# Kernel tuning notes

Measured on AMD Instinct MI355X. Metric: run time of the kernel, lower is better.

Reference implementation:

```python
"""One inference step of a 2-layer hybrid decoder trunk built from Hymba-style parallel head groups.

Each layer: x <- LayerNorm(alpha * x + W_out [SSD | MLA | GDN](x)), alpha = (2*DEPTH)**0.25.
One combined input projection feeds three parallel head groups that read the same normalised input:
  SSD : Mamba-2 state-space duality mixer, 16 heads x 64, 2 B/C groups, state 128, causal conv 4
  MLA : multi-head latent attention, 8 heads, kv latent 256, q rank 384, decoupled rotary key 32
  GDN : gated DeltaNet, 4 heads x 128, short causal conv 4 on q/k/v, per-head decay
Every branch output is multiplied by SiLU of its own projected gate path (SSD/GDN: gated RMSNorm),
the three outputs are concatenated (width 2048) into one output projection.

Inputs
  x_prompt        (BATCH, SEQ, D_MODEL)          positions 0..SEQ-1
  x_sample        (DEC_BATCH, DEC_SEQ, D_MODEL)  positions PAST_LEN..PAST_LEN+DEC_SEQ-1
  cache_kv_latent (DEPTH, N_PHYS, PAGE_SIZE, MLA_KV_RANK)  paged MLA latent rows
  cache_k_rope    (DEPTH, N_PHYS, PAGE_SIZE, MLA_ROPE)     paged rotated decoupled keys
  state_ssd_conv  (DEPTH, DEC_BATCH, CONV_WIDTH-1, SSD_CONV_DIM)
  state_ssd       (DEPTH, DEC_BATCH, SSD_HEADS, SSD_HEAD_DIM, SSD_STATE)
  state_gdn_conv  (DEPTH, DEC_BATCH, CONV_WIDTH-1, GDN_CONV_DIM)
  state_gdn       (DEPTH, DEC_BATCH, GDN_HEADS, GDN_HEAD_DIM, GDN_HEAD_DIM)
  page_table      (DEC_BATCH, N_PAGES) int32, N_PAGES = PAST_LEN // PAGE_SIZE
  followed by the shared weights.
Output tuple (14 arrays)
  y_prompt (BATCH, SEQ, D_MODEL), y_sample (DEC_BATCH, DEC_SEQ, D_MODEL),
  prompt group: kv_latent rows (DEPTH, BATCH, SEQ, MLA_KV_RANK), k_rope rows (DEPTH, BATCH, SEQ, MLA_ROPE),
                ssd_conv (DEPTH, BATCH, CONV_WIDTH-1, SSD_CONV_DIM), ssd (DEPTH, BATCH, SSD_HEADS, SSD_HEAD_DIM, SSD_STATE),
                gdn_conv (DEPTH, BATCH, CONV_WIDTH-1, GDN_CONV_DIM), gdn (DEPTH, BATCH, GDN_HEADS, GDN_HEAD_DIM, GDN_HEAD_DIM)
  sample group: the same six with BATCH -> DEC_BATCH and SEQ -> DEC_SEQ.
"""
import math
import jax
import jax.numpy as jnp
from jax import lax
import numpy as np

D_MODEL = 1024
BATCH = 8
SEQ = 2048
DEPTH = 2
DEC_BATCH = 32
DEC_SEQ = 4
PAST_LEN = 16384
PAGE_SIZE = 128

CONV_WIDTH = 4
SSD_HEADS = 16
SSD_HEAD_DIM = 64
SSD_WIDTH = SSD_HEADS * SSD_HEAD_DIM
SSD_GROUPS = 2
SSD_STATE = 128
SSD_CONV_DIM = SSD_WIDTH + 2 * SSD_GROUPS * SSD_STATE
SSD_CHUNK = 128
MLA_HEADS = 8
MLA_NOPE = 64
MLA_ROPE = 32
MLA_V = 64
MLA_WIDTH = MLA_HEADS * MLA_V
MLA_Q_RANK = 384
MLA_KV_RANK = 256
MLA_SCALE = (MLA_NOPE + MLA_ROPE) ** -0.5
ROPE_THETA = 10000.0
Q_BLOCK = 128
GDN_HEADS = 4
GDN_HEAD_DIM = 128
GDN_WIDTH = GDN_HEADS * GDN_HEAD_DIM
GDN_CONV_DIM = 3 * GDN_WIDTH
GDN_CHUNK = 64

MIX_WIDTH = SSD_WIDTH + MLA_WIDTH + GDN_WIDTH
IN_SIZES = (SSD_WIDTH, SSD_CONV_DIM, SSD_HEADS,
            MLA_Q_RANK, MLA_KV_RANK, MLA_ROPE, MLA_WIDTH,
            GDN_CONV_DIM, GDN_WIDTH, GDN_HEADS, GDN_HEADS)
IN_WIDTH = sum(IN_SIZES)
IN_OFFSETS = tuple(int(o) for o in np.cumsum(IN_SIZES)[:-1])

DEEPNORM_ALPHA = (2 * DEPTH) ** 0.25
DEEPNORM_BETA = (8 * DEPTH) ** -0.25
LN_EPS = 1e-5
RMS_EPS = 1e-6
L2_EPS = 1e-6


def layer_norm(x, g, b):
    xf = x.astype(jnp.float32)
    mu = jnp.mean(xf, -1, keepdims=True)
    var = jnp.mean(jnp.square(xf - mu), -1, keepdims=True)
    return ((xf - mu) * lax.rsqrt(var + LN_EPS) * g + b).astype(x.dtype)


def rms_norm(x, g):
    xf = x.astype(jnp.float32)
    return (xf * lax.rsqrt(jnp.mean(xf * xf, -1, keepdims=True) + RMS_EPS) * g).astype(x.dtype)


def l2_normalize(x):
    return x * lax.rsqrt(jnp.sum(x * x, -1, keepdims=True) + L2_EPS)


def causal_conv(x, prev, w):
    xp = jnp.concatenate([prev.astype(x.dtype), x], axis=1)
    y = lax.conv_general_dilated(xp, w[:, None, :].astype(x.dtype), (1,), 'VALID',
                                 dimension_numbers=('NWC', 'WIO', 'NWC'),
                                 feature_group_count=x.shape[-1])
    return y, xp[:, xp.shape[1] - (CONV_WIDTH - 1):]


def rope(x, pos):
    half = x.shape[-1] // 2
    inv = ROPE_THETA ** (-jnp.arange(half, dtype=jnp.float32) / half)
    ang = pos.astype(jnp.float32)[:, None] * inv[None, :]
    cos, sin = jnp.cos(ang)[:, None, :], jnp.sin(ang)[:, None, :]
    xf = x.astype(jnp.float32)
    x1, x2 = xf[..., :half], xf[..., half:]
    return jnp.concatenate([x1 * cos - x2 * sin, x2 * cos + x1 * sin], -1).astype(x.dtype)


def chunk_len(t, c):
    return c if t % c == 0 else t


def to_chunks(a, L):
    b, t = a.shape[:2]
    return jnp.moveaxis(a.reshape(b, t // L, L, *a.shape[2:]), 1, 0)


def from_chunks(a):
    nc, b, L = a.shape[:3]
    return jnp.moveaxis(a, 0, 1).reshape(b, nc * L, *a.shape[3:])


def ssd_scan(x, dt, a, bm, cm, h0):
    '''Mamba-2 SSD, chunked; exact per-token recurrence h_t = exp(dt_t a) h_{t-1} + dt_t x_t B_t^T, y_t = h_t C_t.
    x (B,T,H,P), dt (B,T,H), a (H,), bm/cm (B,T,H,N), h0 (B,H,P,N); float32.'''
    L = chunk_len(x.shape[1], SSD_CHUNK)
    causal = jnp.tril(jnp.ones((L, L), bool))

    def step(h, inp):
        xc, dtc, bc, cc = inp
        acum = jnp.cumsum(dtc * a, axis=1)
        seg = acum[:, :, None, :] - acum[:, None, :, :]
        decay = jnp.exp(jnp.where(causal[None, :, :, None], seg, -jnp.inf))
        xdt = xc * dtc[..., None]
        scores = jnp.einsum('bthn,bshn->btsh', cc, bc) * decay
        y_in = jnp.einsum('btsh,bshp->bthp', scores, xdt)
        y_st = jnp.einsum('bthn,bhpn->bthp', cc, h) * jnp.exp(acum)[..., None]
        last = acum[:, -1]
        wdec = jnp.exp(last[:, None, :] - acum)
        h_new = h * jnp.exp(last)[:, :, None, None] + jnp.einsum('bshn,bshp->bhpn', bc * wdec[..., None], xdt)
        return h_new, y_in + y_st

    h_fin, ys = lax.scan(step, h0, (to_chunks(x, L), to_chunks(dt, L), to_chunks(bm, L), to_chunks(cm, L)))
    return from_chunks(ys), h_fin


def gdn_scan(q, k, v, g, beta, s0):
    '''Gated delta rule, chunked (WY form); exact per-token recurrence
    S_t = exp(g_t) (S_{t-1} - beta_t k_t k_t^T S_{t-1}) + beta_t k_t v_t^T, o_t = S_t^T q_t.
    q,k,v (B,T,H,D), g/beta (B,T,H), s0 (B,H,Dk,Dv); float32.'''
    L = chunk_len(q.shape[1], GDN_CHUNK)
    incl = jnp.tril(jnp.ones((L, L), bool))
    strict = jnp.tril(jnp.ones((L, L), bool), -1)
    eye = jnp.eye(L, dtype=jnp.float32)

    def step(s, inp):
        qc, kc, vc, gc, bc = inp
        gcum = jnp.cumsum(gc, axis=1)
        gh = jnp.swapaxes(gcum, 1, 2)
        diff = gh[..., :, None] - gh[..., None, :]
        dec = jnp.exp(jnp.where(incl, diff, -jnp.inf))
        kb = kc * bc[..., None]
        amat = jnp.where(strict, jnp.einsum('bthd,bshd->bhts', kb, kc) * dec, 0.0)
        tmat = lax.linalg.triangular_solve(amat + eye, jnp.broadcast_to(eye, amat.shape),
                                           left_side=True, lower=True)
        u = jnp.einsum('bhts,bshe->bthe', tmat, vc * bc[..., None])
        w = jnp.einsum('bhts,bshd->bthd', tmat, kb * jnp.exp(gcum)[..., None])
        v_new = u - jnp.einsum('bthd,bhde->bthe', w, s)
        attn = jnp.where(incl, jnp.einsum('bthd,bshd->bhts', qc, kc) * dec, 0.0)
        o = (jnp.einsum('bthd,bhde->bthe', qc * jnp.exp(gcum)[..., None], s)
             + jnp.einsum('bhts,bshe->bthe', attn, v_new))
        last = gcum[:, -1]
        kd = kc * jnp.exp(last[:, None, :] - gcum)[..., None]
        s_new = s * jnp.exp(last)[..., None, None] + jnp.einsum('bshd,bshe->bhde', kd, v_new)
        return s_new, o

    s_fin, os_ = lax.scan(step, s0, (to_chunks(q, L), to_chunks(k, L), to_chunks(v, L),
                                     to_chunks(g, L), to_chunks(beta, L)))
    return from_chunks(os_), s_fin


def mla_attention(q_lat, q_rope, kv_lat, k_rope, q_pos):
    '''Causal latent attention. q_lat (B,T,H,R), q_rope (B,T,H,Dr), kv_lat (B,S,R), k_rope (B,S,Dr),
    key positions 0..S-1, query positions q_pos (T,). Returns latent outputs (B,T,H,R).'''
    nt = q_lat.shape[1]
    k_pos = jnp.arange(kv_lat.shape[1])

    def attend(blk):
        ql, qr, qp = blk
        s = (jnp.einsum('bthr,bsr->bhts', ql, kv_lat)
             + jnp.einsum('bthd,bsd->bhts', qr, k_rope)).astype(jnp.float32) * MLA_SCALE
        s = jnp.where(k_pos[None, :] <= qp[:, None], s, -jnp.inf)
        p = jax.nn.softmax(s, axis=-1).astype(kv_lat.dtype)
        return jnp.einsum('bhts,bsr->bthr', p, kv_lat)

    if nt > Q_BLOCK and nt % Q_BLOCK == 0:
        blocks = (to_chunks(q_lat, Q_BLOCK), to_chunks(q_rope, Q_BLOCK), q_pos.reshape(nt // Q_BLOCK, Q_BLOCK))
        return from_chunks(lax.map(attend, blocks))
    return attend((q_lat, q_rope, q_pos))


def mixer_layer(x, pos, past_lat, past_rope, ssd_conv_prev, ssd_prev, gdn_conv_prev, gdn_prev,
                w_in, ssd_conv_w, ssd_conv_b, ssd_dt_bias, ssd_a_log, ssd_d, ssd_norm_w,
                mla_q_norm_w, mla_w_uq, mla_kv_norm_w, mla_w_uk, mla_w_uv,
                gdn_conv_w, gdn_dt_bias, gdn_a_log, gdn_norm_w, w_out, ln_g, ln_b):
    nb, nt, _ = x.shape
    f32 = jnp.float32
    proj = x @ w_in
    (ssd_z, ssd_xbc, ssd_dt, mla_cq, mla_ckv, mla_kr, mla_gate,
     gdn_qkv, gdn_z, gdn_b, gdn_a) = jnp.split(proj, IN_OFFSETS, axis=-1)

    xbc, ssd_conv_new = causal_conv(ssd_xbc, ssd_conv_prev, ssd_conv_w)
    xbc = jax.nn.silu(xbc + ssd_conv_b)
    xs, bs, cs = jnp.split(xbc, (SSD_WIDTH, SSD_WIDTH + SSD_GROUPS * SSD_STATE), axis=-1)
    xh = xs.reshape(nb, nt, SSD_HEADS, SSD_HEAD_DIM).astype(f32)
    rep = SSD_HEADS // SSD_GROUPS
    bh = jnp.repeat(bs.reshape(nb, nt, SSD_GROUPS, SSD_STATE).astype(f32), rep, axis=2)
    ch = jnp.repeat(cs.reshape(nb, nt, SSD_GROUPS, SSD_STATE).astype(f32), rep, axis=2)
    dt = jax.nn.softplus(ssd_dt.astype(f32) + ssd_dt_bias)
    a = -jnp.exp(ssd_a_log.astype(f32))
    y, ssd_new = ssd_scan(xh, dt, a, bh, ch, ssd_prev.astype(f32))
    y = y + ssd_d.astype(f32)[:, None] * xh
    y = (y.reshape(nb, nt, SSD_WIDTH) * jax.nn.silu(ssd_z.astype(f32))).reshape(nb, nt, SSD_GROUPS, -1)
    y_ssd = rms_norm(y, ssd_norm_w.reshape(SSD_GROUPS, -1)).reshape(nb, nt, SSD_WIDTH).astype(x.dtype)

    cq = rms_norm(mla_cq, mla_q_norm_w)
    q = (cq @ mla_w_uq).reshape(nb, nt, MLA_HEADS, MLA_NOPE + MLA_ROPE)
    q_nope, q_rope = q[..., :MLA_NOPE], rope(q[..., MLA_NOPE:], pos)
    ckv = rms_norm(mla_ckv, mla_kv_norm_w)
    kr = rope(mla_kr[:, :, None, :], pos)[:, :, 0]
    q_lat = jnp.einsum('bthd,rhd->bthr', q_nope, mla_w_uk)
    keys_lat = jnp.concatenate([past_lat.astype(x.dtype), ckv], axis=1)
    keys_rope = jnp.concatenate([past_rope.astype(x.dtype), kr], axis=1)
    o_lat = mla_attention(q_lat, q_rope, keys_lat, keys_rope, pos)
    o = jnp.einsum('bthr,rhd->bthd', o_lat, mla_w_uv).reshape(nb, nt, MLA_WIDTH)
    y_mla = o * jax.nn.silu(mla_gate)

    qkv, gdn_conv_new = causal_conv(gdn_qkv, gdn_conv_prev, gdn_conv_w)
    qkv = jax.nn.silu(qkv).astype(f32).reshape(nb, nt, 3, GDN_HEADS, GDN_HEAD_DIM)
    gq = l2_normalize(qkv[:, :, 0]) * GDN_HEAD_DIM ** -0.5
    gk = l2_normalize(qkv[:, :, 1])
    gv = qkv[:, :, 2]
    beta = jax.nn.sigmoid(gdn_b.astype(f32))
    g = -jnp.exp(gdn_a_log.astype(f32)) * jax.nn.softplus(gdn_a.astype(f32) + gdn_dt_bias)
    go, gdn_new = gdn_scan(gq, gk, gv, g, beta, gdn_prev.astype(f32))
    go = rms_norm(go, gdn_norm_w) * jax.nn.silu(gdn_z.astype(f32).reshape(nb, nt, GDN_HEADS, GDN_HEAD_DIM))
    y_gdn = go.reshape(nb, nt, GDN_WIDTH).astype(x.dtype)

    mix = jnp.concatenate([y_ssd, y_mla, y_gdn], axis=-1)
    x_new = layer_norm(DEEPNORM_ALPHA * x + mix @ w_out, ln_g, ln_b)
    return x_new, (ckv, kr, ssd_conv_new, ssd_new.astype(x.dtype), gdn_conv_new, gdn_new.astype(x.dtype))


def trunk(x, pos, past_lat, past_rope, ssd_conv, ssd_state, gdn_conv, gdn_state,
          emb_ln_g, emb_ln_b, layer_weights):
    h = layer_norm(x, emb_ln_g, emb_ln_b)
    new = []
    for l in range(DEPTH):
        h, st = mixer_layer(h, pos, past_lat[l], past_rope[l], ssd_conv[l], ssd_state[l],
                            gdn_conv[l], gdn_state[l], *[w[l] for w in layer_weights])
        new.append(st)
    return h, tuple(jnp.stack(s) for s in zip(*new))


def setup_inputs(seed: int = 0) -> dict:
    key = jax.random.key(seed)
    ks = list(jax.random.split(key, 32))
    f32 = jnp.float32

    def nrm(i, shape, scale):
        return jax.random.normal(ks[i], shape, f32) * scale

    def gain(i, n):
        return 1.0 + nrm(i, (DEPTH, n), 0.02)

    def dt_bias(i, n):
        dt = jnp.exp(jax.random.uniform(ks[i], (DEPTH, n), f32, math.log(1e-3), math.log(1e-1)))
        return dt + jnp.log(-jnp.expm1(-dt))

    def a_log(i, n):
        return jnp.log(jax.random.uniform(ks[i], (DEPTH, n), f32, 1.0, 16.0))

    n_pages = PAST_LEN // PAGE_SIZE
    n_used = DEC_BATCH * n_pages
    n_phys = n_used + max(1, n_used // 4)
    page_table = jax.random.permutation(ks[0], n_phys)[:n_used].reshape(DEC_BATCH, n_pages).astype(jnp.int32)
    return {
        'x_prompt': nrm(1, (BATCH, SEQ, D_MODEL), 1.0),
        'x_sample': nrm(2, (DEC_BATCH, DEC_SEQ, D_MODEL), 1.0),
        'cache_kv_latent': nrm(3, (DEPTH, n_phys, PAGE_SIZE, MLA_KV_RANK), 1.0),
        'cache_k_rope': nrm(4, (DEPTH, n_phys, PAGE_SIZE, MLA_ROPE), 1.0),
        'state_ssd_conv': nrm(5, (DEPTH, DEC_BATCH, CONV_WIDTH - 1, SSD_CONV_DIM), 1.0),
        'state_ssd': nrm(6, (DEPTH, DEC_BATCH, SSD_HEADS, SSD_HEAD_DIM, SSD_STATE), 0.1),
        'state_gdn_conv': nrm(7, (DEPTH, DEC_BATCH, CONV_WIDTH - 1, GDN_CONV_DIM), 1.0),
        'state_gdn': nrm(8, (DEPTH, DEC_BATCH, GDN_HEADS, GDN_HEAD_DIM, GDN_HEAD_DIM), 0.1),
        'page_table': page_table,
        'emb_ln_g': 1.0 + nrm(9, (D_MODEL,), 0.02),
        'emb_ln_b': nrm(10, (D_MODEL,), 0.02),
        'w_in': nrm(11, (DEPTH, D_MODEL, IN_WIDTH), D_MODEL ** -0.5),
        'ssd_conv_w': nrm(12, (DEPTH, CONV_WIDTH, SSD_CONV_DIM), CONV_WIDTH ** -0.5),
        'ssd_conv_b': nrm(13, (DEPTH, SSD_CONV_DIM), 0.02),
        'ssd_dt_bias': dt_bias(14, SSD_HEADS),
        'ssd_a_log': a_log(15, SSD_HEADS),
        'ssd_d': gain(16, SSD_HEADS),
        'ssd_norm_w': gain(17, SSD_WIDTH),
        'mla_q_norm_w': gain(18, MLA_Q_RANK),
        'mla_w_uq': nrm(19, (DEPTH, MLA_Q_RANK, MLA_HEADS * (MLA_NOPE + MLA_ROPE)), MLA_Q_RANK ** -0.5),
        'mla_kv_norm_w': gain(20, MLA_KV_RANK),
        'mla_w_uk': nrm(21, (DEPTH, MLA_KV_RANK, MLA_HEADS, MLA_NOPE), MLA_KV_RANK ** -0.5),
        'mla_w_uv': nrm(22, (DEPTH, MLA_KV_RANK, MLA_HEADS, MLA_V), MLA_KV_RANK ** -0.5),
        'gdn_conv_w': nrm(23, (DEPTH, CONV_WIDTH, GDN_CONV_DIM), CONV_WIDTH ** -0.5),
        'gdn_dt_bias': dt_bias(24, GDN_HEADS),
        'gdn_a_log': a_log(25, GDN_HEADS),
        'gdn_norm_w': gain(26, GDN_HEAD_DIM),
        'w_out': nrm(27, (DEPTH, MIX_WIDTH, D_MODEL), DEEPNORM_BETA * MIX_WIDTH ** -0.5),
        'ln_g': gain(28, D_MODEL),
        'ln_b': nrm(29, (DEPTH, D_MODEL), 0.02),
    }


def reference(x_prompt, x_sample, cache_kv_latent, cache_k_rope, state_ssd_conv, state_ssd,
              state_gdn_conv, state_gdn, page_table, emb_ln_g, emb_ln_b, w_in, ssd_conv_w, ssd_conv_b,
              ssd_dt_bias, ssd_a_log, ssd_d, ssd_norm_w, mla_q_norm_w, mla_w_uq, mla_kv_norm_w,
              mla_w_uk, mla_w_uv, gdn_conv_w, gdn_dt_bias, gdn_a_log, gdn_norm_w, w_out, ln_g, ln_b):
    layer_weights = (w_in, ssd_conv_w, ssd_conv_b, ssd_dt_bias, ssd_a_log, ssd_d, ssd_norm_w,
                     mla_q_norm_w, mla_w_uq, mla_kv_norm_w, mla_w_uk, mla_w_uv,
                     gdn_conv_w, gdn_dt_bias, gdn_a_log, gdn_norm_w, w_out, ln_g, ln_b)
    dtype = x_prompt.dtype

    bp, tp, _ = x_prompt.shape
    pos_p = jnp.arange(tp)
    y_prompt, (p_lat, p_rope, p_ssd_conv, p_ssd, p_gdn_conv, p_gdn) = trunk(
        x_prompt, pos_p,
        jnp.zeros((DEPTH, bp, 0, MLA_KV_RANK), dtype), jnp.zeros((DEPTH, bp, 0, MLA_ROPE), dtype),
        jnp.zeros((DEPTH, bp, CONV_WIDTH - 1, SSD_CONV_DIM), dtype),
        jnp.zeros((DEPTH, bp, SSD_HEADS, SSD_HEAD_DIM, SSD_STATE), dtype),
        jnp.zeros((DEPTH, bp, CONV_WIDTH - 1, GDN_CONV_DIM), dtype),
        jnp.zeros((DEPTH, bp, GDN_HEADS, GDN_HEAD_DIM, GDN_HEAD_DIM), dtype),
        emb_ln_g, emb_ln_b, layer_weights)

    bs, ts, _ = x_sample.shape
    past_len = page_table.shape[1] * PAGE_SIZE
    pos_s = past_len + jnp.arange(ts)
    past_lat = [cache_kv_latent[l][page_table].reshape(bs, past_len, MLA_KV_RANK) for l in range(DEPTH)]
    past_rope = [cache_k_rope[l][page_table].reshape(bs, past_len, MLA_ROPE) for l in range(DEPTH)]
    y_sample, (s_lat, s_rope, s_ssd_conv, s_ssd, s_gdn_conv, s_gdn) = trunk(
        x_sample, pos_s, past_lat, past_rope, state_ssd_conv, state_ssd, state_gdn_conv, state_gdn,
        emb_ln_g, emb_ln_b, layer_weights)

    return (y_prompt, y_sample, p_lat, p_rope, p_ssd_conv, p_ssd, p_gdn_conv, p_gdn,
            s_lat, s_rope, s_ssd_conv, s_ssd, s_gdn_conv, s_gdn)
```

## Files before the change

### kernel.hip

```cpp
#include <hip/hip_runtime.h>
#include <cstdio>
#include <cstdint>

#define LAS __attribute__((address_space(3)))
#define GAS __attribute__((address_space(1)))
typedef unsigned short bf16;
typedef short bf16x8 __attribute__((ext_vector_type(8)));
typedef short bf16x4 __attribute__((ext_vector_type(4)));
typedef float f32x4 __attribute__((ext_vector_type(4)));
typedef float f32x2 __attribute__((ext_vector_type(2)));
typedef float f32x16 __attribute__((ext_vector_type(16)));
typedef unsigned u32x4 __attribute__((ext_vector_type(4)));
typedef unsigned u32x2 __attribute__((ext_vector_type(2)));

namespace pg8 {
#define PG8_LAS __attribute__((address_space(3)))
typedef unsigned short bf16_t;
constexpr int BM = 256, BK = 64, HALF = 128, HTB = HALF * BK * 2, STAGE_BYTES = 8 * HTB, NXCD = 8, WGM = 8;
__host__ __device__ __forceinline__ int lds_byte(int r, int c) { const int st = (r >> 4) * 2 + (c >> 5), rr = r & 15, cc = c & 31, ob = rr * 64 + cc * 2; return st * 1024 + (ob ^ (((ob >> 9) & 1) << 5)); }
__host__ __device__ __forceinline__ void stage_rc(int b, int& R, int& C) { const int st = b / 1024, sb = b % 1024, swz = sb ^ (((sb >> 9) & 1) << 5); R = (st >> 1) * 16 + swz / 64; C = (st & 1) * 32 + (swz % 64) / 2; }
__host__ __device__ __forceinline__ int perm32(int rho) { const int n = rho >> 4, i = rho & 15; return 8 * (i >> 2) + 4 * n + (i & 3); }
struct Unit { int pm, pn; };
struct Gemm { const bf16_t* A; const bf16_t* Bt; int M, N, K, lda, ldb; };
struct StaticOrder {
    int nM, nN, nwg, G, c;
    __host__ __device__ void init(int M, int N, int G_, int c_) { nM = M / BM; nN = N / BM; nwg = nM * nN; G = G_; c = c_; }
    __host__ __device__ bool next(int i, Unit& u) const {
        const long L = (long)i * G + c; if (L >= nwg) return false;
        int wgid = (int)L; { const int q = nwg / NXCD, r = nwg % NXCD, xcd = wgid % NXCD, off = wgid / NXCD; wgid = (xcd < r ? xcd * (q + 1) : r * (q + 1) + (xcd - r) * q) + off; }
        const int nig = WGM * nN, gid = wgid / nig, fm = gid * WGM, gsz = (nM - fm) < WGM ? (nM - fm) : WGM;
        u.pm = fm + ((wgid % nig) % gsz); u.pn = (wgid % nig) / gsz; return true;
    }
    __device__ __forceinline__ void a_ready(const Unit&) const {}
    __device__ __forceinline__ void done(const Unit&) const {}
};
__device__ __forceinline__ unsigned cvt_pk_bf16(float lo, float hi) { unsigned r; asm volatile("v_cvt_pk_bf16_f32 %0, %1, %2" : "=v"(r) : "v"(lo), "v"(hi)); return r; }
struct EpiBf16 {
    static constexpr bool PERM = true, AFTER_DRAIN = false;
    bf16_t* O; int ldc; int remap;
    __device__ __forceinline__ void operator()(const f32x4 (&acc)[2][2][4][2], const Unit& u, int wr, int wc, int fr, int fq) const {
        const int row0 = u.pm * BM + wr * 64 + fr, colb = u.pn * BM + wc * 32 + 8 * fq;
#pragma unroll
        for (int ai = 0; ai < 2; ++ai)
#pragma unroll
            for (int m = 0; m < 4; ++m) { bf16_t* rowp = O + (size_t)(row0 + ai * HALF + m * 16) * ldc;
#pragma unroll
                for (int bj = 0; bj < 2; ++bj) { int c = colb + bj * HALF; if (remap) c = (c >> 6) * 96 + (c & 63);
                    const f32x4 v0 = acc[ai][bj][m][0], v1 = acc[ai][bj][m][1];
                    u32x4 w; w.x = cvt_pk_bf16(v0[0], v0[1]); w.y = cvt_pk_bf16(v0[2], v0[3]); w.z = cvt_pk_bf16(v1[0], v1[1]); w.w = cvt_pk_bf16(v1[2], v1[3]);
                    *(u32x4*)(rowp + c) = w; } }
    }
};
struct EpiF32Res {
    static constexpr bool PERM = false, AFTER_DRAIN = false;
    float* Y; const float* X; int ldc; float alpha;
    __device__ __forceinline__ void operator()(const f32x4 (&acc)[2][2][4][2], const Unit& u, int wr, int wc, int fr, int fq) const {
        const int row0 = u.pm * BM + wr * 64 + fr, col0 = u.pn * BM + wc * 32 + 4 * fq;
#pragma unroll
        for (int ai = 0; ai < 2; ++ai)
#pragma unroll
            for (int m = 0; m < 4; ++m) { const size_t ro = (size_t)(row0 + ai * HALF + m * 16) * ldc + col0;
#pragma unroll
                for (int bj = 0; bj < 2; ++bj)
#pragma unroll
                    for (int n = 0; n < 2; ++n) { const f32x4 x = *(const f32x4*)(X + ro + bj * HALF + n * 16); *(f32x4*)(Y + ro + bj * HALF + n * 16) = acc[ai][bj][m][n] + x * alpha; } }
    }
};
template <class Epi, class Sched, bool ALIGN_EPI = false, bool SP2 = false>
__device__ __forceinline__ void gemm_phase(PG8_LAS unsigned char* lds, const Gemm g, const Sched& S, const Epi& E) {
    int tid_ = threadIdx.x; asm volatile("" : "+v"(tid_));
    const int tid = tid_, wid = __builtin_amdgcn_readfirstlane(tid >> 6), lane = tid & 63, wr = wid >> 2, wc = wid & 3, fr = lane & 15, fq = lane >> 4;
    const int K = g.K, nt = K / BK;
    unsigned voffA[2], voffB[2];
#pragma unroll
    for (int i = 0; i < 2; ++i) { int R, C; stage_rc(tid * 16 + i * 8192, R, C); const int Rb = Epi::PERM ? ((R & ~31) + perm32(R & 31)) : R;
        voffA[i] = (unsigned)(R * g.lda + C) * 2u; voffB[i] = (unsigned)(Rb * g.ldb + C) * 2u; }
    const size_t kstep = (size_t)(BK * 2);
    const size_t hstepA = (size_t)HALF * g.lda * 2, hstepB = (size_t)HALF * g.ldb * 2;
    const size_t tstepA = 2 * hstepA, tstepB = 2 * hstepB;
    const unsigned ldsw = (unsigned)wid * 1024u;
    const int aoff = lds_byte(wr * 64 + fr, fq * 8), boff = lds_byte(wc * 32 + fr, fq * 8);
#define PG8_SA(b, h) (((b) * 2 + (h)) * HTB)
#define PG8_SB(b, h) ((4 + (b) * 2 + (h)) * HTB)
#define PG8_STAGE(bufoff, gbase, voff) do { _Pragma("unroll") for (int _i = 0; _i < 2; ++_i) \
        __builtin_amdgcn_global_load_lds((const unsigned*)((const char*)(gbase) + (voff)[_i]), (PG8_LAS unsigned*)(lds + (bufoff) + ldsw + _i * 8192), 16, 0, 0); } while (0)
#define PG8_LDA(dst, b, h) do { _Pragma("unroll") for (int m = 0; m < 4; ++m) _Pragma("unroll") for (int k = 0; k < 2; ++k) dst[m][k] = *(const PG8_LAS bf16x8*)(lds + PG8_SA(b, h) + aoff + m * 2048 + k * 1024); } while (0)
#define PG8_LDB(dst, b, h) do { _Pragma("unroll") for (int n = 0; n < 2; ++n) _Pragma("unroll") for (int k = 0; k < 2; ++k) dst[n][k] = *(const PG8_LAS bf16x8*)(lds + PG8_SB(b, h) + boff + n * 2048 + k * 1024); } while (0)
#define PG8_MMA(ai, bj, At, Bt) do { __builtin_amdgcn_s_setprio(1); _Pragma("unroll") for (int m = 0; m < 4; ++m) _Pragma("unroll") for (int n = 0; n < 2; ++n) _Pragma("unroll") for (int k = 0; k < 2; ++k) \
        acc[ai][bj][m][n] = __builtin_amdgcn_mfma_f32_16x16x32_bf16(Bt[n][k], At[m][k], acc[ai][bj][m][n], 0, 0, 0); __builtin_amdgcn_s_setprio(0); } while (0)
#define PG8_WAIT_V(n) asm volatile("s_waitcnt vmcnt(" #n ")" ::: "memory")
#define PG8_WAIT_L(n) asm volatile("s_waitcnt lgkmcnt(" #n ")" ::: "memory")
#define PG8_BAR __builtin_amdgcn_s_barrier()
#define PG8_SCHED __builtin_amdgcn_sched_barrier(0)
    Unit cur, nxt; int ui = 0;
    if (!S.next(0, cur)) return;
    f32x4 acc[2][2][4][2];
#pragma unroll
    for (int a = 0; a < 2; ++a)
#pragma unroll
        for (int b = 0; b < 2; ++b)
#pragma unroll
            for (int m = 0; m < 4; ++m)
#pragma unroll
                for (int n = 0; n < 2; ++n) acc[a][b][m][n] = (f32x4){0.f, 0.f, 0.f, 0.f};
    bf16x8 At[4][2], B0[2][2], B1[2][2];
    const char* cA = (const char*)g.A + (size_t)cur.pm * tstepA; const char* cB = (const char*)g.Bt + (size_t)cur.pn * tstepB;
    S.a_ready(cur);
    if constexpr (SP2) {
        PG8_STAGE(PG8_SB(0, 0), cB, voffB); PG8_STAGE(PG8_SB(0, 1), cB + hstepB, voffB); PG8_STAGE(PG8_SA(0, 0), cA, voffA); PG8_STAGE(PG8_SA(0, 1), cA + hstepA, voffA);
        if (wr == 1) PG8_BAR;
        PG8_WAIT_V(2); PG8_BAR;
        PG8_STAGE(PG8_SB(1, 0), cB + kstep, voffB); PG8_STAGE(PG8_SA(1, 0), cA + kstep, voffA); PG8_STAGE(PG8_SB(1, 1), cB + hstepB + kstep, voffB);
        PG8_WAIT_V(6); PG8_BAR;
    } else {
        PG8_STAGE(PG8_SB(0, 0), cB, voffB); PG8_STAGE(PG8_SA(0, 0), cA, voffA); PG8_STAGE(PG8_SB(0, 1), cB + hstepB, voffB); PG8_STAGE(PG8_SA(0, 1), cA + hstepA, voffA);
        if (wr == 1) PG8_BAR;
        PG8_WAIT_V(4); PG8_BAR;
        PG8_STAGE(PG8_SB(1, 0), cB + kstep, voffB); PG8_STAGE(PG8_SA(1, 0), cA + kstep, voffA); PG8_STAGE(PG8_SB(1, 1), cB + hstepB + kstep, voffB);
        PG8_WAIT_V(6); PG8_BAR;
    }
    for (;;) {
        const bool has_next = S.next(ui + 1, nxt);
        const char* nA = has_next ? (const char*)g.A + (size_t)nxt.pm * tstepA : cA; const char* nB = has_next ? (const char*)g.Bt + (size_t)nxt.pn * tstepB : cB;
        for (int t = 0; t < nt; t += 2) {
            const bool last = (t == nt - 2);
            const char* a1 = cA + (size_t)(t + 1) * kstep;
            const char* a2 = last ? nA : cA + (size_t)(t + 2) * kstep; const char* b2 = last ? nB : cB + (size_t)(t + 2) * kstep;
            const char* a3 = a2 + kstep; const char* b3 = b2 + kstep;
            if (last && has_next) S.a_ready(nxt);
            if constexpr (SP2) {
            PG8_LDB(B0, 0, 0); PG8_LDB(B1, 0, 1); PG8_SCHED; PG8_LDA(At, 0, 0); PG8_STAGE(PG8_SA(1, 1), a1 + hstepA, voffA);
            PG8_WAIT_V(8); PG8_WAIT_L(0); PG8_BAR; PG8_MMA(0, 0, At, B0); PG8_MMA(0, 1, At, B1); PG8_BAR; PG8_SCHED;
            PG8_LDA(At, 0, 1); PG8_STAGE(PG8_SB(0, 0), b2, voffB); PG8_STAGE(PG8_SB(0, 1), b2 + hstepB, voffB); PG8_STAGE(PG8_SA(0, 0), a2, voffA);
            PG8_WAIT_V(8); PG8_WAIT_L(0); PG8_BAR; PG8_MMA(1, 0, At, B0); PG8_MMA(1, 1, At, B1); PG8_BAR; PG8_SCHED;
            PG8_LDB(B0, 1, 0); PG8_LDB(B1, 1, 1); PG8_SCHED; PG8_LDA(At, 1, 0); PG8_STAGE(PG8_SA(0, 1), a2 + hstepA, voffA);
            PG8_WAIT_V(8); PG8_WAIT_L(0); PG8_BAR; PG8_MMA(0, 0, At, B0); PG8_MMA(0, 1, At, B1); PG8_BAR; PG8_SCHED;
            PG8_LDA(At, 1, 1); PG8_STAGE(PG8_SB(1, 0), b3, voffB); PG8_STAGE(PG8_SB(1, 1), b3 + hstepB, voffB); PG8_STAGE(PG8_SA(1, 0), a3, voffA);
            PG8_WAIT_V(8); PG8_WAIT_L(0); PG8_BAR; PG8_MMA(1, 0, At, B0); PG8_MMA(1, 1, At, B1); PG8_BAR; PG8_SCHED;
            } else {
            PG8_LDB(B0, 0, 0); PG8_SCHED; PG8_LDA(At, 0, 0); PG8_STAGE(PG8_SA(1, 1), a1 + hstepA, voffA);
            PG8_WAIT_L(8); PG8_BAR; PG8_WAIT_L(0); PG8_MMA(0, 0, At, B0); PG8_BAR; PG8_SCHED;
            PG8_LDB(B1, 0, 1); PG8_STAGE(PG8_SB(0, 0), b2, voffB);
            PG8_BAR; PG8_WAIT_L(0); PG8_MMA(0, 1, At, B1); PG8_BAR;
            PG8_LDA(At, 0, 1); PG8_STAGE(PG8_SA(0, 0), a2, voffA);
            PG8_BAR; PG8_WAIT_L(0); PG8_MMA(1, 0, At, B0); PG8_BAR; PG8_SCHED;
            PG8_STAGE(PG8_SB(0, 1), b2 + hstepB, voffB);
            PG8_WAIT_V(6); PG8_BAR; PG8_MMA(1, 1, At, B1); PG8_BAR;
            PG8_LDB(B0, 1, 0); PG8_SCHED; PG8_LDA(At, 1, 0); PG8_STAGE(PG8_SA(0, 1), a2 + hstepA, voffA);
            PG8_WAIT_L(8); PG8_BAR; PG8_WAIT_L(0); PG8_MMA(0, 0, At, B0); PG8_BAR; PG8_SCHED;
            PG8_LDB(B1, 1, 1); PG8_STAGE(PG8_SB(1, 0), b3, voffB);
            PG8_BAR; PG8_WAIT_L(0); PG8_MMA(0, 1, At, B1); PG8_BAR;
            PG8_LDA(At, 1, 1); PG8_STAGE(PG8_SA(1, 0), a3, voffA);
            PG8_BAR; PG8_WAIT_L(0); PG8_MMA(1, 0, At, B0); PG8_BAR; PG8_SCHED;
            PG8_STAGE(PG8_SB(1, 1), b3 + hstepB, voffB);
            PG8_WAIT_V(6); PG8_BAR; PG8_MMA(1, 1, At, B1); PG8_BAR;
            }
        }
        if constexpr (ALIGN_EPI) { if (wr == 0) PG8_BAR; }
        if constexpr (!Epi::AFTER_DRAIN) { E(acc, cur, wr, wc, fr, fq); S.done(cur); }
        if (!has_next) break;
#pragma unroll
        for (int a = 0; a < 2; ++a)
#pragma unroll
            for (int b = 0; b < 2; ++b)
#pragma unroll
                for (int m = 0; m < 4; ++m)
#pragma unroll
                    for (int n = 0; n < 2; ++n) acc[a][b][m][n] = (f32x4){0.f, 0.f, 0.f, 0.f};
        cur = nxt; cA = nA; cB = nB; ++ui;
        if constexpr (ALIGN_EPI) { if (wr == 1) PG8_BAR; }
    }
    PG8_WAIT_V(0);
    if constexpr (!ALIGN_EPI) { if (wr == 0) PG8_BAR; }
    PG8_BAR;
    if constexpr (Epi::AFTER_DRAIN) { E.fused(acc, cur, wr, wc, fr, fq, lds, wid, lane); S.done(cur); }
#undef PG8_SA
#undef PG8_SB
#undef PG8_STAGE
#undef PG8_LDA
#undef PG8_LDB
#undef PG8_MMA
#undef PG8_WAIT_V
#undef PG8_WAIT_L
#undef PG8_BAR
#undef PG8_SCHED
}
}

constexpr int DM = 1024, NPB = 8, SEQ = 2048, NP = NPB * SEQ, NSB = 32, DSQ = 4, NS = NSB * DSQ, MT = NP + NS, MP = 16640;
constexpr int PASTL = 16384, PAGE = 128, NPAGES = 128, NPHYS = 5120;
constexpr int INW = 5816, INWP = 5888, MIXW = 2048;
constexpr int O_SSDZ = 0, O_XBC = 1024, O_DT = 2560, O_CQ = 2576, O_CKV = 2960, O_KR = 3216, O_GATE = 3248, O_GQKV = 3760, O_GZ = 5296, O_GB = 5808, O_GA = 5812;
constexpr float LN_EPS = 1e-5f, RMS_EPS = 1e-6f, L2_EPS = 1e-6f, ALPHA = 1.41421356237309515f;
constexpr float LOG2E = 1.4426950408889634f;
constexpr float ATT_SC = 0.10206207261596575f * LOG2E;
constexpr size_t OUT_YP = 0, OUT_YS = OUT_YP + 16777216, OUT_PLAT = OUT_YS + 131072, OUT_PROPE = OUT_PLAT + 8388608, OUT_PSC = OUT_PROPE + 1048576, OUT_PSSD = OUT_PSC + 73728,
                 OUT_PGC = OUT_PSSD + 2097152, OUT_PGDN = OUT_PGC + 73728, OUT_SLAT = OUT_PGDN + 1048576, OUT_SROPE = OUT_SLAT + 65536, OUT_SSC = OUT_SROPE + 8192,
                 OUT_SSSD = OUT_SSC + 294912, OUT_SGC = OUT_SSSD + 8388608, OUT_SGDN = OUT_SGC + 294912, OUT_END = OUT_SGDN + 4194304;
enum { I_XP = 0, I_XS, I_CLAT, I_CROPE, I_SSC, I_SSD, I_SGC, I_SGDN, I_PT, I_EG, I_EB, I_WIN, I_SCW, I_SCB, I_SDTB, I_SALOG, I_SD, I_SNW, I_QNW, I_WUQ, I_KVNW, I_WUK, I_WUV,
       I_GCW, I_GDTB, I_GALOG, I_GNW, I_WOUT, I_LNG, I_LNB, N_IN };
constexpr size_t MiB = 1u << 20;
constexpr size_t WS_CTL = 0, CTL_ZERO_BYTES = 1 * MiB;
constexpr size_t WS_WIN = 2 * MiB, WS_WOUT = 26 * MiB, WS_WUQ = 34 * MiB, WS_WUK = 36 * MiB, WS_WUV = 37 * MiB, WS_WABS = 38 * MiB, WS_ROPECS = 42 * MiB;
constexpr size_t WS_XF = 46 * MiB, WS_XN = 112 * MiB, WS_PROJ = 146 * MiB, WS_CQN = 334 * MiB, WS_CKVN = 347 * MiB, WS_KROPE = 356 * MiB, WS_Q = 358 * MiB, WS_KK = 383 * MiB;
constexpr size_t WS_VT = 407 * MiB, WS_QLAT = 423 * MiB, WS_CC = 424 * MiB, WS_ACUM = 432 * MiB, WS_YI = 433 * MiB, WS_HLOC = 497 * MiB, WS_YG = 561 * MiB, WS_SSQ = 593 * MiB;
constexpr size_t WS_GNW = 594 * MiB, WS_GQG = 610 * MiB, WS_GKDT = 626 * MiB, WS_GU = 642 * MiB, WS_GATT = 674 * MiB, WS_GEG = 682 * MiB, WS_PARTO = 683 * MiB, WS_PARTML = 699 * MiB;
constexpr size_t WS_MIX = 700 * MiB, WS_Y = 766 * MiB, WS_END = 832 * MiB;
static_assert(WS_WIN + (size_t)2 * INWP * DM * 2 <= WS_WOUT && WS_XF + (size_t)MT * DM * 4 <= WS_XN && WS_XN + (size_t)MP * DM * 2 <= WS_PROJ && WS_PROJ + (size_t)MP * INWP * 2 <= WS_CQN, "ws map");
static_assert(WS_CQN + (size_t)MP * 384 * 2 <= WS_CKVN && WS_CKVN + (size_t)MP * 256 * 2 <= WS_KROPE && WS_Q + (size_t)MP * 768 * 2 <= WS_KK && WS_MIX + (size_t)MP * MIXW * 2 <= WS_Y && WS_Y + (size_t)MT * DM * 4 <= WS_END, "ws map");
constexpr int CW_BAR = 4096;
constexpr int CW_Q = 16384;
constexpr int LDS_BYTES = 147456, MISC_OFF = 144 * 1024 - 256;
constexpr int NWAVES = 8, NTHR = 512;

#define LDS_WAIT() asm volatile("s_waitcnt lgkmcnt(0)" ::: "memory")
#define VM_WAIT() asm volatile("s_waitcnt vmcnt(0)" ::: "memory")
__device__ __forceinline__ float bflo(unsigned w) { return __uint_as_float(w << 16); }
__device__ __forceinline__ float bfhi(unsigned w) { return __uint_as_float(w & 0xffff0000u); }
__device__ __forceinline__ float bf2f(bf16 v) { return __uint_as_float((unsigned)v << 16); }
__device__ __forceinline__ unsigned pk2(float lo, float hi) { unsigned r; asm volatile("v_cvt_pk_bf16_f32 %0, %1, %2" : "=v"(r) : "v"(lo), "v"(hi)); return r; }
__device__ __forceinline__ bf16 f2bf(float f) { return (bf16)(pk2(f, 0.f) & 0xffffu); }
__device__ __forceinline__ float silu_f(float x) { return x * __builtin_amdgcn_rcpf(1.f + __expf(-x)); }
__device__ __forceinline__ float sigmoid_f(float x) { return __builtin_amdgcn_rcpf(1.f + __expf(-x)); }
__device__ __forceinline__ float softplus_f(float x) { return x > 20.f ? x : log1pf(__expf(x)); }
__device__ __forceinline__ float wave_sum(float v) {
    v += __builtin_bit_cast(float, __builtin_amdgcn_update_dpp(0, __builtin_bit_cast(int, v), 0xB1, 0xF, 0xF, true));
    v += __builtin_bit_cast(float, __builtin_amdgcn_update_dpp(0, __builtin_bit_cast(int, v), 0x4E, 0xF, 0xF, true));
    v += __builtin_bit_cast(float, __builtin_amdgcn_update_dpp(0, __builtin_bit_cast(int, v), 0x141, 0xF, 0xF, true));
    v += __builtin_bit_cast(float, __builtin_amdgcn_update_dpp(0, __builtin_bit_cast(int, v), 0x140, 0xF, 0xF, true));
    v += __builtin_bit_cast(float, __builtin_amdgcn_update_dpp(0, __builtin_bit_cast(int, v), 0x142, 0xA, 0xF, false));
    v += __builtin_bit_cast(float, __builtin_amdgcn_update_dpp(0, __builtin_bit_cast(int, v), 0x143, 0xC, 0xF, false));
    return __builtin_bit_cast(float, __builtin_amdgcn_readlane(__builtin_bit_cast(int, v), 63));
}
__device__ __forceinline__ float half_sum(float v) { float a = v, b = v; asm volatile("s_nop 1\n\tv_permlane32_swap_b32 %0, %1\n\ts_nop 1" : "+v"(a), "+v"(b)); return a + b; }
__device__ __forceinline__ float half_max(float v) { float a = v, b = v; asm volatile("s_nop 1\n\tv_permlane32_swap_b32 %0, %1\n\ts_nop 1" : "+v"(a), "+v"(b)); return fmaxf(a, b); }
__device__ __forceinline__ float row16_sum(float v) { float a = v, b = v; asm volatile("s_nop 1\n\tv_permlane16_swap_b32 %0, %1\n\ts_nop 1" : "+v"(a), "+v"(b)); return a + b; }
__device__ __forceinline__ float wave_scan_incl(float v, int lane) {
#pragma unroll
    for (int o = 1; o < 64; o <<= 1) { const float t = __shfl_up(v, o); if (lane >= o) v += t; }
    return v;
}
__device__ __forceinline__ f32x4 mfma16(bf16x8 a, bf16x8 b, f32x4 c) { return __builtin_amdgcn_mfma_f32_16x16x32_bf16(a, b, c, 0, 0, 0); }
__device__ __forceinline__ f32x16 mfma32(bf16x8 a, bf16x8 b, f32x16 c) { return __builtin_amdgcn_mfma_f32_32x32x16_bf16(a, b, c, 0, 0, 0); }
__device__ __forceinline__ bf16x8 frag16(const bf16* base, int pitch, int row0, int k0, int lane) { return *(const bf16x8*)(base + (row0 + (lane & 15)) * pitch + k0 + 8 * (lane >> 4)); }
__device__ __forceinline__ bf16x8 frag16p(const bf16* base, int pitch, int row0, int k0, int lane) {
    const bf16* p = base + (row0 + (lane & 15)) * pitch + k0 + 4 * (lane >> 4);
    const bf16x4 lo = *(const bf16x4*)p, hi = *(const bf16x4*)(p + 16);
    return (bf16x8){lo[0], lo[1], lo[2], lo[3], hi[0], hi[1], hi[2], hi[3]};
}
__device__ __forceinline__ bf16x8 accpair(f32x4 a, f32x4 b) { u32x4 w; w.x = pk2(a[0], a[1]); w.y = pk2(a[2], a[3]); w.z = pk2(b[0], b[1]); w.w = pk2(b[2], b[3]); return __builtin_bit_cast(bf16x8, w); }

#define XB_TMO      128
#define XB_XCNT(j)  (256  + 64 * (j))
#define XB_XSUB(j)  (1280 + 64 * (j))
#define XB_XGEN(j)  (2304 + 64 * (j))
#define XB_TOP      3328
#define XB_TOPGEN   3392
#define XCD_BAR_WORDS 3456
#define XB_SPIN_CAP (1u << 18)

__device__ __forceinline__ unsigned xb_ld(unsigned* p)              { return __hip_atomic_load(p, __ATOMIC_RELAXED, __HIP_MEMORY_SCOPE_AGENT); }
__device__ __forceinline__ unsigned xb_add(unsigned* p, unsigned v) { return __hip_atomic_fetch_add(p, v, __ATOMIC_RELAXED, __HIP_MEMORY_SCOPE_AGENT); }
__device__ __forceinline__ unsigned xb_xcc_id() { return (unsigned)__builtin_amdgcn_s_getreg((3 << 11) | 20) & 0xFu; }
#define XB_SPIN(cond, bar) do { unsigned _sp = 0; while (cond) { __builtin_amdgcn_s_sleep(1); \
    if ((++_sp & 255u) == 0u) { if (xb_ld(&(bar)[XB_TMO])) break; if (_sp > XB_SPIN_CAP) { atomicAdd(&(bar)[XB_TMO], 1u); break; } } } } while (0)

struct XcdBarrier {
    unsigned* bar; unsigned x;
    volatile LAS unsigned* st;
};

__device__ __forceinline__ XcdBarrier xcd_barrier_post(unsigned* bar, volatile LAS unsigned* st) {
    XcdBarrier b; b.bar = bar; b.x = xb_xcc_id(); b.st = st;
    if (threadIdx.x == 0) (void)xb_add(&bar[XB_XCNT(b.x)], 1u);
    return b;
}
__device__ __forceinline__ void xcd_barrier_complete(unsigned* bar, unsigned x, unsigned& nloc, unsigned& nx) {
    const unsigned G = gridDim.x * gridDim.y * gridDim.z;
    unsigned sum, cnt, mine, sp = 0u;
    for (;;) {
        sum = 0u; cnt = 0u; mine = 0u;
#pragma unroll
        for (unsigned j = 0; j < 16; ++j) { const unsigned c = xb_ld(&bar[XB_XCNT(j)]); sum += c; cnt += (c > 0u) ? 1u : 0u; mine = (j == x) ? c : mine; }
        if (sum == G) break;
        __builtin_amdgcn_s_sleep(1);
        if ((++sp & 255u) == 0u) { if (xb_ld(&bar[XB_TMO])) break; if (sp > XB_SPIN_CAP) { atomicAdd(&bar[XB_TMO], 1u); break; } }
    }
    nloc = mine > 0u ? mine : 1u; nx = cnt > 0u ? cnt : 1u;
}

__device__ __forceinline__ void xcd_barrier(const XcdBarrier& b) {
    asm volatile("s_waitcnt vmcnt(0)" ::: "memory");
    __syncthreads();
    if (threadIdx.x == 0) {
        unsigned* bar = b.bar;
        __builtin_amdgcn_s_waitcnt(0);
        unsigned nloc = b.st[0], nx = b.st[1];
        if (nloc == 0u) { xcd_barrier_complete(bar, b.x, nloc, nx); b.st[0] = nloc; b.st[1] = nx; }
        const unsigned old = xb_add(&bar[XB_XSUB(b.x)], 1u);
        const unsigned gen = old / nloc;
        if (old + 1u == (gen + 1u) * nloc) {
            __builtin_amdgcn_fence(__ATOMIC_RELEASE, "agent");
            asm volatile("s_waitcnt vmcnt(0)" ::: "memory");
            const unsigned og = xb_add(&bar[XB_TOP], 1u);
            const unsigned tg = og / nx;
            if (og + 1u == (tg + 1u) * nx) xb_add(&bar[XB_TOPGEN], 1u);
            else XB_SPIN(xb_ld(&bar[XB_TOPGEN]) == tg, bar);
            __builtin_amdgcn_fence(__ATOMIC_ACQUIRE, "agent");
            xb_add(&bar[XB_XGEN(b.x)], 1u);
            asm volatile("s_waitcnt vmcnt(0)" ::: "memory");
        } else {
            XB_SPIN(xb_ld(&bar[XB_XGEN(b.x)]) == gen, bar);
            __builtin_amdgcn_fence(__ATOMIC_ACQUIRE, "agent");
            asm volatile("s_waitcnt vmcnt(0)" ::: "memory");
        }
    }
    __syncthreads();
}

struct KArgs { const float* in[N_IN]; float* out; unsigned char* ws; int ph_lo, ph_hi; };
#define WSP(T, off) ((T*)(ws + (off)))
#define CAS __attribute__((address_space(4)))
#define ENTER() const CAS KArgs* kp_ = (const CAS KArgs*)__builtin_amdgcn_kernarg_segment_ptr(); asm volatile("" : "+s"(kp_)); const CAS KArgs& a = *kp_; unsigned char* ws = a.ws; asm volatile("" : "+v"(tid)); const int lane = tid & 63, wave = __builtin_amdgcn_readfirstlane(tid >> 6); (void)lane; (void)wave

__device__ __forceinline__ int q_next(unsigned* ctr, volatile unsigned* slot, int tid) {
    __syncthreads();
    if (tid == 0) *slot = __hip_atomic_fetch_add(ctr, 1u, __ATOMIC_RELAXED, __HIP_MEMORY_SCOPE_AGENT);
    __syncthreads();
    return __builtin_amdgcn_readfirstlane((int)*slot);
}

__device__ __forceinline__ void tr_item(const float* W, int K, int N, int Npad, bf16* WT, float* scr, int item, int lane) {
    const int nblk = Npad / 32, kb = item / nblk, nb = item % nblk, k0 = 64 * kb, n0 = 32 * nb;
    const int n = n0 + (lane & 31);
#pragma unroll
    for (int i = 0; i < 32; ++i) { const int kk = 2 * i + (lane >> 5); scr[kk * 33 + (lane & 31)] = (n < N) ? W[(size_t)(k0 + kk) * N + n] : 0.f; }
    LDS_WAIT(); asm volatile("" ::: "memory");
    const int c = lane & 7;
#pragma unroll
    for (int j = 0; j < 4; ++j) { const int nn = (lane >> 3) + 8 * j; const float* s = scr + (8 * c) * 33 + nn;
        u32x4 o; o.x = pk2(s[0 * 33], s[1 * 33]); o.y = pk2(s[2 * 33], s[3 * 33]); o.z = pk2(s[4 * 33], s[5 * 33]); o.w = pk2(s[6 * 33], s[7 * 33]);
        *(u32x4*)(WT + (size_t)(n0 + nn) * K + k0 + 8 * c) = o; }
    LDS_WAIT(); asm volatile("" ::: "memory");
}
__device__ __forceinline__ void ln_row(const float* xrow, const float* g, const float* b, float* of32, bf16* obf, int lane) {
    f32x4 v[4]; float s = 0.f;
#pragma unroll
    for (int j = 0; j < 4; ++j) { v[j] = *(const f32x4*)(xrow + 4 * lane + 256 * j); s += (v[j].x + v[j].y) + (v[j].z + v[j].w); }
    const float mean = wave_sum(s) * (1.f / DM); float s2 = 0.f;
#pragma unroll
    for (int j = 0; j < 4; ++j) { v[j] = v[j] - mean; s2 += (v[j].x * v[j].x + v[j].y * v[j].y) + (v[j].z * v[j].z + v[j].w * v[j].w); }
    const float rstd = 1.f / sqrtf(wave_sum(s2) * (1.f / DM) + LN_EPS);
#pragma unroll
    for (int j = 0; j < 4; ++j) { const f32x4 gg = *(const f32x4*)(g + 4 * lane + 256 * j), bb = *(const f32x4*)(b + 4 * lane + 256 * j); const f32x4 o = v[j] * rstd * gg + bb;
        if (of32) *(f32x4*)(of32 + 4 * lane + 256 * j) = o;
        if (obf) { u32x2 w; w.x = pk2(o.x, o.y); w.y = pk2(o.z, o.w); *(u32x2*)(obf + 4 * lane + 256 * j) = w; } }
}
__device__ __forceinline__ void ln_row2(const float* x1, const float* x2, const float* g, const float* b, float* of1, bf16* ob1, float* of2, bf16* ob2, int lane) {
    f32x4 v[2][4]; float s[2] = {0.f, 0.f};
#pragma unroll
    for (int j = 0; j < 4; ++j) { v[0][j] = *(const f32x4*)(x1 + 4 * lane + 256 * j); v[1][j] = *(const f32x4*)(x2 + 4 * lane + 256 * j); }
#pragma unroll
    for (int r = 0; r < 2; ++r)
#pragma unroll
        for (int j = 0; j < 4; ++j) s[r] += (v[r][j].x + v[r][j].y) + (v[r][j].z + v[r][j].w);
    float rstd[2];
#pragma unroll
    for (int r = 0; r < 2; ++r) { const float mean = wave_sum(s[r]) * (1.f / DM); float s2 = 0.f;
#pragma unroll
        for (int j = 0; j < 4; ++j) { v[r][j] = v[r][j] - mean; s2 += (v[r][j].x * v[r][j].x + v[r][j].y * v[r][j].y) + (v[r][j].z * v[r][j].z + v[r][j].w * v[r][j].w); }
        rstd[r] = 1.f / sqrtf(wave_sum(s2) * (1.f / DM) + LN_EPS); }
#pragma unroll
    for (int j = 0; j < 4; ++j) { const f32x4 gg = *(const f32x4*)(g + 4 * lane + 256 * j), bb = *(const f32x4*)(b + 4 * lane + 256 * j);
#pragma unroll
        for (int r = 0; r < 2; ++r) { const f32x4 o = v[r][j] * rstd[r] * gg + bb; float* of = r ? of2 : of1; bf16* ob = r ? ob2 : ob1;
            if (of) *(f32x4*)(of + 4 * lane + 256 * j) = o;
            if (ob) { u32x2 w; w.x = pk2(o.x, o.y); w.y = pk2(o.z, o.w); *(u32x2*)(ob + 4 * lane + 256 * j) = w; } } }
}
__device__ __forceinline__ void ph_prologue(unsigned char* lds, int tid, int bid, int G) { ENTER();
    float* scr = (float*)(lds + wave * 8448);
    const int gw = bid * NWAVES + wave, NGW = G * NWAVES, gt = bid * NTHR + tid, NGT = G * NTHR;
    constexpr int IT_IN = 16 * 184, IT_OUT = 32 * 32, IT_UQ = 6 * 24, IT_UK = 4 * 16, IT_L = IT_IN + IT_OUT + IT_UQ + 2 * IT_UK;
    for (int it = gw; it < 2 * IT_L; it += NGW) {
        const int l = it / IT_L; int r = it % IT_L;
        if (r < IT_IN) { tr_item(a.in[I_WIN] + (size_t)l * DM * INW, DM, INW, INWP, WSP(bf16, WS_WIN) + (size_t)l * INWP * DM, scr, r, lane); continue; } r -= IT_IN;
        if (r < IT_OUT) { tr_item(a.in[I_WOUT] + (size_t)l * MIXW * DM, MIXW, DM, DM, WSP(bf16, WS_WOUT) + (size_t)l * DM * MIXW, scr, r, lane); continue; } r -= IT_OUT;
        if (r < IT_UQ) { tr_item(a.in[I_WUQ] + (size_t)l * 384 * 768, 384, 768, 768, WSP(bf16, WS_WUQ) + (size_t)l * 768 * 384, scr, r, lane); continue; } r -= IT_UQ;
        if (r < IT_UK) { tr_item(a.in[I_WUK] + (size_t)l * 256 * 512, 256, 512, 512, WSP(bf16, WS_WUK) + (size_t)l * 512 * 256, scr, r, lane); continue; } r -= IT_UK;
        tr_item(a.in[I_WUV] + (size_t)l * 256 * 512, 256, 512, 512, WSP(bf16, WS_WUV) + (size_t)l * 512 * 256, scr, r, lane);
    }
    for (int e = gt; e < 2 * 2048 * 384; e += NGT) {
        const int k = e % 384, n = (e / 384) % 2048, l = e / (384 * 2048), h = n >> 8, r = n & 255;
        const float* pq = a.in[I_WUQ] + ((size_t)l * 384 + k) * 768 + h * 96; const float* pk = a.in[I_WUK] + ((size_t)l * 256 + r) * 512 + h * 64;
        float s = 0.f;
#pragma unroll 4
        for (int d = 0; d < 64; d += 4) { const f32x4 x = *(const f32x4*)(pq + d), y = *(const f32x4*)(pk + d); s += x.x * y.x + x.y * y.y + x.z * y.z + x.w * y.w; }
        WSP(bf16, WS_WABS)[e] = f2bf(s);
    }
    for (int e = gt; e < MT * 16; e += NGT) {
        const int i = e & 15, m = e >> 4; const int pos = (m < NP) ? (m & (SEQ - 1)) : (PASTL + ((m - NP) & 3));
        const float inv = powf(10000.f, -(float)i * (1.f / 16.f)); const float ang = (float)pos * inv;
        float sn, cs; sincosf(ang, &sn, &cs);
        WSP(float, WS_ROPECS)[m * 32 + i] = cs; WSP(float, WS_ROPECS)[m * 32 + 16 + i] = sn;
    }
    for (int m = gw; m < MT; m += 2 * NGW) {
        const int m2 = m + NGW; const bool has2 = m2 < MT; const int mm2 = has2 ? m2 : m;
        const float* xr = (m < NP) ? a.in[I_XP] + (size_t)m * DM : a.in[I_XS] + (size_t)(m - NP) * DM;
        const float* xr2 = (mm2 < NP) ? a.in[I_XP] + (size_t)mm2 * DM : a.in[I_XS] + (size_t)(mm2 - NP) * DM;
        ln_row2(xr, xr2, a.in[I_EG], a.in[I_EB], WSP(float, WS_XF) + (size_t)m * DM, WSP(bf16, WS_XN) + (size_t)m * DM, WSP(float, WS_XF) + (size_t)mm2 * DM, WSP(bf16, WS_XN) + (size_t)mm2 * DM, lane);
    }
}

__device__ __forceinline__ void e1_unit(int l, int unit, int tid) { ENTER();
    const bf16* PROJ = WSP(bf16, WS_PROJ); const float* RC = WSP(float, WS_ROPECS);
    const int m0 = unit * 32 + wave * 4;
    {
        unsigned w[4][3];
#pragma unroll
        for (int i = 0; i < 4; ++i) { const bf16* pr = PROJ + (size_t)(m0 + i) * INWP + O_CQ + 2 * lane; w[i][0] = *(const unsigned*)pr; w[i][1] = *(const unsigned*)(pr + 128); w[i][2] = *(const unsigned*)(pr + 256); }
        const float* nw = a.in[I_QNW] + l * 384 + 2 * lane; const float n0 = nw[0], n1 = nw[1], n2 = nw[128], n3 = nw[129], n4 = nw[256], n5 = nw[257];
#pragma unroll
        for (int i = 0; i < 4; ++i) { const float x0 = bflo(w[i][0]), x1 = bfhi(w[i][0]), x2 = bflo(w[i][1]), x3 = bfhi(w[i][1]), x4 = bflo(w[i][2]), x5 = bfhi(w[i][2]);
            const float r = 1.f / sqrtf(wave_sum(x0 * x0 + x1 * x1 + x2 * x2 + x3 * x3 + x4 * x4 + x5 * x5) * (1.f / 384.f) + RMS_EPS);
            bf16* o = WSP(bf16, WS_CQN) + (size_t)(m0 + i) * 384 + 2 * lane;
            *(unsigned*)(o) = pk2(x0 * r * n0, x1 * r * n1); *(unsigned*)(o + 128) = pk2(x2 * r * n2, x3 * r * n3); *(unsigned*)(o + 256) = pk2(x4 * r * n4, x5 * r * n5); }
    }
    {
        u32x2 w[4];
#pragma unroll
        for (int i = 0; i < 4; ++i) w[i] = *(const u32x2*)(PROJ + (size_t)(m0 + i) * INWP + O_CKV + 4 * lane);
        const f32x4 nw = *(const f32x4*)(a.in[I_KVNW] + l * 256 + 4 * lane);
#pragma unroll
        for (int i = 0; i < 4; ++i) { const int m = m0 + i; const float x0 = bflo(w[i].x), x1 = bfhi(w[i].x), x2 = bflo(w[i].y), x3 = bfhi(w[i].y);
            const float r = 1.f / sqrtf(wave_sum(x0 * x0 + x1 * x1 + x2 * x2 + x3 * x3) * (1.f / 256.f) + RMS_EPS);
            const f32x4 v = (f32x4){x0 * r * nw.x, x1 * r * nw.y, x2 * r * nw.z, x3 * r * nw.w};
            float* o = (m >= NP) ? a.out + OUT_SLAT + ((size_t)l * NS + (m - NP)) * 256 : a.out + OUT_PLAT + ((size_t)l * NP + m) * 256;
            *(f32x4*)(o + 4 * lane) = v;
            u32x2 ww; ww.x = pk2(v.x, v.y); ww.y = pk2(v.z, v.w); *(u32x2*)(WSP(bf16, WS_CKVN) + (size_t)m * 256 + 4 * lane) = ww; }
    }
    {
        const int i = lane >> 4, j = lane & 15, m = m0 + i; const bf16* pr = PROJ + (size_t)m * INWP + O_KR;
        const float x1 = bf2f(pr[j]), x2 = bf2f(pr[16 + j]), c = RC[m * 32 + j], s = RC[m * 32 + 16 + j];
        const float o1 = x1 * c - x2 * s, o2 = x2 * c + x1 * s; const bool samp = m >= NP;
        float* o = samp ? a.out + OUT_SROPE + ((size_t)l * NS + (m - NP)) * 32 : a.out + OUT_PROPE + ((size_t)l * NP + m) * 32;
        o[j] = o1; o[16 + j] = o2;
        const bf16 b1 = f2bf(o1), b2 = f2bf(o2);
        bf16* kr = WSP(bf16, WS_KROPE) + (size_t)m * 32; kr[j] = b1; kr[16 + j] = b2;
        if (!samp) { bf16* kk = WSP(bf16, WS_KK) + (size_t)m * 768 + 64;
#pragma unroll
            for (int h = 0; h < 8; ++h) { kk[h * 96 + j] = b1; kk[h * 96 + 16 + j] = b2; } }
    }
    for (int i = 0; i < 4; ++i) {
        const int m = m0 + i; const bool samp = m >= NP; const int sb = samp ? (m - NP) >> 2 : m >> 11, st = samp ? (m - NP) & 3 : m & (SEQ - 1), T = samp ? DSQ : SEQ;
        if (st >= T - 3) { const int j = st - (T - 3); const bf16* pr = PROJ + (size_t)m * INWP;
            float* o1 = samp ? a.out + OUT_SSC + ((size_t)(l * NSB + sb) * 3 + j) * 1536 : a.out + OUT_PSC + ((size_t)(l * NPB + sb) * 3 + j) * 1536;
            float* o2 = samp ? a.out + OUT_SGC + ((size_t)(l * NSB + sb) * 3 + j) * 1536 : a.out + OUT_PGC + ((size_t)(l * NPB + sb) * 3 + j) * 1536;
            for (int c = 2 * lane; c < 1536; c += 128) {
                const unsigned w1 = *(const unsigned*)(pr + O_XBC + c), w2 = *(const unsigned*)(pr + O_GQKV + c);
                o1[c] = bflo(w1); o1[c + 1] = bfhi(w1); o2[c] = bflo(w2); o2[c + 1] = bfhi(w2); } }
    }
}

template <int NR, bool SILU_BIAS>
__device__ __forceinline__ void conv_pair(const bf16* colp  , int r0, bool first, const float* wp  , const float* bp  , f32x2 (&y)[NR]) {
    f32x2 w[4];
#pragma unroll
    for (int j = 0; j < 4; ++j) w[j] = (f32x2){wp[j * 1536], wp[j * 1536 + 1]};
    const f32x2 bias = bp ? (f32x2){bp[0], bp[1]} : (f32x2){0.f, 0.f};
    f32x2 h[3];
#pragma unroll
    for (int j = 0; j < 3; ++j) { const int r = r0 - 3 + j; unsigned v = 0u; if (!(first && r < 0)) v = *(const unsigned*)(colp + (long)r * INWP); h[j] = (f32x2){bflo(v), bfhi(v)}; }
#pragma unroll
    for (int i = 0; i < NR; ++i) {
        const unsigned v = *(const unsigned*)(colp + (long)(r0 + i) * INWP); const f32x2 cur = (f32x2){bflo(v), bfhi(v)};
        f32x2 s = w[0] * h[0] + w[1] * h[1] + w[2] * h[2] + w[3] * cur + bias;
        y[i] = (f32x2){silu_f(s.x), silu_f(s.y)};
        h[0] = h[1]; h[1] = h[2]; h[2] = cur;
    }
}


template <int NR>
__device__ __forceinline__ void conv_load(const bf16* colp, int r0, bool first, unsigned (&raw)[NR + 3]) {
#pragma unroll
    for (int j = 0; j < 3; ++j) { const int r = r0 - 3 + j; unsigned v = 0u; if (!(first && r < 0)) v = *(const unsigned*)(colp + (long)r * INWP); raw[j] = v; }
#pragma unroll
    for (int i = 0; i < NR; ++i) raw[3 + i] = *(const unsigned*)(colp + (long)(r0 + i) * INWP);
}
template <int NR>
__device__ __forceinline__ void conv_apply(const unsigned (&raw)[NR + 3], const float* wp, const float* bp, f32x2 (&y)[NR]) {
    f32x2 w[4];
#pragma unroll
    for (int j = 0; j < 4; ++j) w[j] = (f32x2){wp[j * 1536], wp[j * 1536 + 1]};
    const f32x2 bias = bp ? (f32x2){bp[0], bp[1]} : (f32x2){0.f, 0.f};
#pragma unroll
    for (int i = 0; i < NR; ++i) {
        const f32x2 h0 = (f32x2){bflo(raw[i]), bfhi(raw[i])}, h1 = (f32x2){bflo(raw[i + 1]), bfhi(raw[i + 1])}, h2 = (f32x2){bflo(raw[i + 2]), bfhi(raw[i + 2])}, cur = (f32x2){bflo(raw[i + 3]), bfhi(raw[i + 3])};
        const f32x2 s = w[0] * h0 + w[1] * h1 + w[2] * h2 + w[3] * cur + bias;
        y[i] = (f32x2){silu_f(s.x), silu_f(s.y)};
    }
}

__device__ __forceinline__ void ssd_s1_unit(int l, int unit, unsigned char* lds, int tid) { ENTER();
    const int g = unit & 1, c = (unit >> 1) & 15, b = unit >> 5, tok0 = b * SEQ + c * 128, q4 = lane >> 4, l15 = lane & 15;
    constexpr int PB = 136;
    const bf16* PROJ = WSP(bf16, WS_PROJ);
    bf16* Bs = (bf16*)lds; bf16* Cs = (bf16*)(lds + 34816); bf16* BT = (bf16*)(lds + 69632);
    float* dts = (float*)(lds + 104448); float* acs = dts + 1024; float* wds = acs + 1024; float* rds = wds + 1024;
    const float* cw = a.in[I_SCW] + (size_t)l * 4 * 1536; const float* cb = a.in[I_SCB] + (size_t)l * 1536;
    {
        const int h = 8 * g + wave; const float dtb = a.in[I_SDTB][l * 16 + h], A = -__expf(a.in[I_SALOG][l * 16 + h]);
        const float r0 = bf2f(PROJ[(size_t)(tok0 + 2 * lane) * INWP + O_DT + h]), r1 = bf2f(PROJ[(size_t)(tok0 + 2 * lane + 1) * INWP + O_DT + h]);
        const float d0 = softplus_f(r0 + dtb), d1 = softplus_f(r1 + dtb), a0 = d0 * A, a1 = d1 * A;
        const float incl = wave_scan_incl(a0 + a1, lane), last = __shfl(incl, 63), ac0 = incl - a1, ac1 = incl;
        const int o = wave * 128 + 2 * lane;
        dts[o] = d0; dts[o + 1] = d1; acs[o] = ac0; acs[o + 1] = ac1; wds[o] = __expf(last - ac0); wds[o + 1] = __expf(last - ac1); rds[o] = 1.f / d0; rds[o + 1] = 1.f / d1;
        float* ACUM = WSP(float, WS_ACUM); ACUM[(size_t)(tok0 + 2 * lane) * 16 + h] = ac0; ACUM[(size_t)(tok0 + 2 * lane + 1) * 16 + h] = ac1;
    }
    {
        const int cp = 2 * lane, r0 = 16 * wave, chB = 1024 + g * 128 + cp, chC = 1280 + g * 128 + cp;
        unsigned rb[19], rc[19];
        conv_load<16>(PROJ + (size_t)tok0 * INWP + O_XBC + chB, r0, c == 0, rb); conv_load<16>(PROJ + (size_t)tok0 * INWP + O_XBC + chC, r0, c == 0, rc);
        f32x2 y[16];
        conv_apply<16>(rb, cw + chB, cb + chB, y);
#pragma unroll
        for (int i = 0; i < 16; ++i) { const int s = r0 + i; *(unsigned*)(Bs + s * PB + cp) = pk2(y[i].x, y[i].y); BT[cp * PB + s] = f2bf(y[i].x); BT[(cp + 1) * PB + s] = f2bf(y[i].y); }
        conv_apply<16>(rc, cw + chC, cb + chC, y);
        bf16* CC = WSP(bf16, WS_CC);
#pragma unroll
        for (int i = 0; i < 16; ++i) { const int t = r0 + i; const unsigned w = pk2(y[i].x, y[i].y); *(unsigned*)(Cs + t * PB + cp) = w; *(unsigned*)(CC + (size_t)(tok0 + t) * 256 + g * 128 + cp) = w; }
    }
    __syncthreads();
    f32x4 gacc[8];
#pragma unroll
    for (int sb = 0; sb < 8; ++sb) { gacc[sb] = (f32x4){0.f, 0.f, 0.f, 0.f};
        if (sb <= wave) {
#pragma unroll
            for (int ks = 0; ks < 4; ++ks) gacc[sb] = mfma16(frag16(Bs, PB, 16 * sb, 32 * ks, lane), frag16(Cs, PB, 16 * wave, 32 * ks, lane), gacc[sb]); } }
    __syncthreads();
    float* YI = WSP(float, WS_YI); float* HLOC = WSP(float, WS_HLOC);
    bf16* XTb = (bf16*)lds;
    unsigned xraw[11];
    const int xcp = 2 * (tid & 31), xr0 = 8 * (tid >> 5);
    conv_load<8>(PROJ + (size_t)tok0 * INWP + O_XBC + (8 * g) * 64 + xcp, xr0, c == 0, xraw);
    { f32x2 y[8]; const int ch = (8 * g) * 64 + xcp; conv_apply<8>(xraw, cw + ch, cb + ch, y);
      conv_load<8>(PROJ + (size_t)tok0 * INWP + O_XBC + ch + 64, xr0, c == 0, xraw);
#pragma unroll
      for (int i = 0; i < 8; ++i) { const int t = xr0 + i; const float dt = dts[t]; XTb[xcp * PB + t] = f2bf(y[i].x * dt); XTb[(xcp + 1) * PB + t] = f2bf(y[i].y * dt); } }
    __syncthreads();
    for (int hh = 0; hh < 8; ++hh) {
        const int h = 8 * g + hh; const float Dh = a.in[I_SD][l * 16 + h];
        const bf16* XT = XTb + (hh & 1) * (64 * PB);
        const int t = 16 * wave + l15; const float at = acs[hh * 128 + t], rd = rds[hh * 128 + t];
        bf16x8 scf[4];
#pragma unroll
        for (int ks = 0; ks < 4; ++ks) { f32x4 v0, v1;
#pragma unroll
            for (int r = 0; r < 4; ++r) { const int s0 = 32 * ks + 4 * q4 + r, s1 = s0 + 16;
                v0[r] = (2 * ks <= wave && s0 <= t) ? gacc[2 * ks][r] * __expf(fminf(at - acs[hh * 128 + s0], 0.f)) : 0.f;
                v1[r] = (2 * ks + 1 <= wave && s1 <= t) ? gacc[2 * ks + 1][r] * __expf(fminf(at - acs[hh * 128 + s1], 0.f)) : 0.f; }
            scf[ks] = accpair(v0, v1); }
#pragma unroll
        for (int pb = 0; pb < 4; ++pb) { f32x4 acc = (f32x4){0.f, 0.f, 0.f, 0.f};
#pragma unroll
            for (int ks = 0; ks < 4; ++ks) if (2 * ks <= wave) acc = mfma16(frag16p(XT, PB, 16 * pb, 32 * ks, lane), scf[ks], acc);
            const int p0 = 16 * pb + 4 * q4; f32x4 o;
#pragma unroll
            for (int r = 0; r < 4; ++r) o[r] = acc[r] + Dh * bf2f(XT[(p0 + r) * PB + t]) * rd;
            *(f32x4*)(YI + (size_t)(tok0 + t) * 1024 + h * 64 + p0) = o; }
        {
            float* hl = HLOC + (size_t)((b * 16 + c) * 16 + h) * 8192;
            bf16x8 bw[4];
#pragma unroll
            for (int ks = 0; ks < 4; ++ks) { const u32x4 w = __builtin_bit_cast(u32x4, frag16(BT, PB, 16 * wave, 32 * ks, lane));
                const f32x4 d0 = *(const f32x4*)(wds + hh * 128 + 32 * ks + 8 * q4), d1 = *(const f32x4*)(wds + hh * 128 + 32 * ks + 8 * q4 + 4);
                u32x4 o; o.x = pk2(bflo(w.x) * d0.x, bfhi(w.x) * d0.y); o.y = pk2(bflo(w.y) * d0.z, bfhi(w.y) * d0.w); o.z = pk2(bflo(w.z) * d1.x, bfhi(w.z) * d1.y); o.w = pk2(bflo(w.w) * d1.z, bfhi(w.w) * d1.w);
                bw[ks] = __builtin_bit_cast(bf16x8, o); }
#pragma unroll
            for (int pb = 0; pb < 4; ++pb) { f32x4 acc = (f32x4){0.f, 0.f, 0.f, 0.f};
#pragma unroll
                for (int ks = 0; ks < 4; ++ks) acc = mfma16(bw[ks], frag16(XT, PB, 16 * pb, 32 * ks, lane), acc);
                *(f32x4*)(hl + (16 * pb + l15) * 128 + 16 * wave + 4 * q4) = acc; }
        }
        if (hh < 7) {
            f32x2 y[8]; const int ch = (h + 1) * 64 + xcp; conv_apply<8>(xraw, cw + ch, cb + ch, y);
            if (hh < 6) conv_load<8>(PROJ + (size_t)tok0 * INWP + O_XBC + ch + 64, xr0, c == 0, xraw);
            bf16* XN = XTb + ((hh + 1) & 1) * (64 * PB);
#pragma unroll
            for (int i = 0; i < 8; ++i) { const int tt = xr0 + i; const float dt = dts[(hh + 1) * 128 + tt]; XN[xcp * PB + tt] = f2bf(y[i].x * dt); XN[(xcp + 1) * PB + tt] = f2bf(y[i].y * dt); }
        }
        __syncthreads();
    }
}

__device__ __forceinline__ void ssd_sample_unit(int l, int unit, unsigned char* lds, int tid) { ENTER();
    const int g = unit & 1, b = unit >> 1, m0 = NP + 4 * b;
    const bf16* PROJ = WSP(bf16, WS_PROJ);
    float* xs = (float*)lds; float* Bv = xs + 2048; float* Cv = Bv + 512; float* ygs = Cv + 512; float* cbm = ygs + 2048; float* dtv = cbm + 16; float* acv = dtv + 32; float* yst = acv + 32;
    for (int idx = tid; idx < 768; idx += NTHR) {
        int ch; float* dst; int ds;
        if (idx < 512) { ch = g * 512 + idx; dst = xs + idx; ds = 512; } else if (idx < 640) { ch = 1024 + g * 128 + (idx - 512); dst = Bv + (idx - 512); ds = 128; } else { ch = 1280 + g * 128 + (idx - 640); dst = Cv + (idx - 640); ds = 128; }
        float xp[7];
#pragma unroll
        for (int j = 0; j < 3; ++j) xp[j] = a.in[I_SSC][((size_t)(l * NSB + b) * 3 + j) * 1536 + ch];
#pragma unroll
        for (int t = 0; t < 4; ++t) xp[3 + t] = bf2f(PROJ[(size_t)(m0 + t) * INWP + O_XBC + ch]);
        const float bias = a.in[I_SCB][l * 1536 + ch]; float w[4];
#pragma unroll
        for (int j = 0; j < 4; ++j) w[j] = a.in[I_SCW][(size_t)(l * 4 + j) * 1536 + ch];
#pragma unroll
        for (int t = 0; t < 4; ++t) dst[t * ds] = silu_f(w[0] * xp[t] + w[1] * xp[t + 1] + w[2] * xp[t + 2] + w[3] * xp[t + 3] + bias);
    }
    if (tid < 32) { const int hh = tid >> 2, t = tid & 3, h = 8 * g + hh; const float dtb = a.in[I_SDTB][l * 16 + h], A = -__expf(a.in[I_SALOG][l * 16 + h]); float ac = 0.f, dt = 0.f;
        for (int j = 0; j < 4; ++j) { const float d = softplus_f(bf2f(PROJ[(size_t)(m0 + j) * INWP + O_DT + h]) + dtb); if (j <= t) { ac += d * A; dt = d; } }
        dtv[hh * 4 + t] = dt; acv[hh * 4 + t] = ac; }
    __syncthreads();
    {
#pragma unroll
        for (int k = 0; k < 2; ++k) { const int pr = 2 * wave + k, t = pr >> 2, s = pr & 3;
            const float v = wave_sum(Cv[t * 128 + lane] * Bv[s * 128 + lane] + Cv[t * 128 + 64 + lane] * Bv[s * 128 + 64 + lane]); if (lane == 0) cbm[pr] = v; }
    }
    __syncthreads();
    for (int hh = 0; hh < 8; ++hh) {
        const int h = 8 * g + hh, p = tid >> 3, n0 = (tid & 7) * 16;
        const float* hin = a.in[I_SSD] + ((size_t)((l * NSB + b) * 16 + h) * 64 + p) * 128 + n0;
        float* hout = a.out + OUT_SSSD + ((size_t)((l * NSB + b) * 16 + h) * 64 + p) * 128 + n0;
        float h0[16];
#pragma unroll
        for (int i = 0; i < 4; ++i) { const f32x4 v = *(const f32x4*)(hin + 4 * i); h0[4 * i] = v.x; h0[4 * i + 1] = v.y; h0[4 * i + 2] = v.z; h0[4 * i + 3] = v.w; }
        const float ac3 = acv[hh * 4 + 3];
#pragma unroll
        for (int t = 0; t < 4; ++t) { float s = 0.f;
#pragma unroll
            for (int i = 0; i < 16; ++i) s += Cv[t * 128 + n0 + i] * h0[i];
            s += __shfl_xor(s, 1); s += __shfl_xor(s, 2); s += __shfl_xor(s, 4);
            if ((tid & 7) == 0) yst[t * 64 + p] = s; }
        float hn[16]; const float e3 = __expf(ac3);
#pragma unroll
        for (int i = 0; i < 16; ++i) hn[i] = e3 * h0[i];
#pragma unroll
        for (int s = 0; s < 4; ++s) { const float cf = __expf(ac3 - acv[hh * 4 + s]) * dtv[hh * 4 + s] * xs[s * 512 + hh * 64 + p];
#pragma unroll
            for (int i = 0; i < 16; ++i) hn[i] += cf * Bv[s * 128 + n0 + i]; }
#pragma unroll
        for (int i = 0; i < 4; ++i) *(f32x4*)(hout + 4 * i) = (f32x4){hn[4 * i], hn[4 * i + 1], hn[4 * i + 2], hn[4 * i + 3]};
        __syncthreads();
        if (tid < 256) { const int t = tid >> 6, pp = tid & 63; const float at = acv[hh * 4 + t]; float y = __expf(at) * yst[t * 64 + pp] + a.in[I_SD][l * 16 + h] * xs[t * 512 + hh * 64 + pp];
            for (int s = 0; s <= t; ++s) y += cbm[t * 4 + s] * __expf(at - acv[hh * 4 + s]) * dtv[hh * 4 + s] * xs[s * 512 + hh * 64 + pp];
            const float z = bf2f(PROJ[(size_t)(m0 + t) * INWP + O_SSDZ + h * 64 + pp]);
            ygs[t * 512 + hh * 64 + pp] = y * silu_f(z); }
        __syncthreads();
    }
    if (wave < 4) { const int t = wave; float ss = 0.f;
#pragma unroll
        for (int j = 0; j < 8; ++j) { const float v = ygs[t * 512 + lane + 64 * j]; ss += v * v; }
        const float rs = 1.f / sqrtf(wave_sum(ss) * (1.f / 512.f) + RMS_EPS);
        bf16* mx = WSP(bf16, WS_MIX) + (size_t)(m0 + t) * MIXW + g * 512;
#pragma unroll
        for (int j = 0; j < 8; ++j) { const int cidx = lane + 64 * j; mx[cidx] = f2bf(ygs[t * 512 + cidx] * rs * a.in[I_SNW][l * 1024 + g * 512 + cidx]); } }
}

__device__ __forceinline__ void gdn_sample_unit(int l, int unit, unsigned char* lds, int tid) { ENTER();
    const int h = unit & 3, b = unit >> 2, m0 = NP + 4 * b;
    const bf16* PROJ = WSP(bf16, WS_PROJ);
    float* qv = (float*)lds; float* kv = qv + 512; float* vv = kv + 512; float* pa = vv + 512; float* pb = pa + 512; float* ot = pb + 512; float* bet = ot + 512; float* gex = bet + 4;
    if (tid < 384) { const int which = tid >> 7, d = tid & 127, ch = which * 512 + h * 128 + d; float xp[7];
#pragma unroll
        for (int j = 0; j < 3; ++j) xp[j] = a.in[I_SGC][((size_t)(l * NSB + b) * 3 + j) * 1536 + ch];
#pragma unroll
        for (int t = 0; t < 4; ++t) xp[3 + t] = bf2f(PROJ[(size_t)(m0 + t) * INWP + O_GQKV + ch]);
        float w[4];
#pragma unroll
        for (int j = 0; j < 4; ++j) w[j] = a.in[I_GCW][(size_t)(l * 4 + j) * 1536 + ch];
        float* dst = qv + which * 512 + d;
#pragma unroll
        for (int t = 0; t < 4; ++t) dst[t * 128] = silu_f(w[0] * xp[t] + w[1] * xp[t + 1] + w[2] * xp[t + 2] + w[3] * xp[t + 3]);
    } else if (tid < 392) { const int t = (tid - 384) & 3;
        if (tid < 388) bet[t] = sigmoid_f(bf2f(PROJ[(size_t)(m0 + t) * INWP + O_GB + h]));
        else gex[t] = __expf(-__expf(a.in[I_GALOG][l * 4 + h]) * softplus_f(bf2f(PROJ[(size_t)(m0 + t) * INWP + O_GA + h]) + a.in[I_GDTB][l * 4 + h])); }
    __syncthreads();
    { const int t = wave >> 1, which = wave & 1; float* arr = (which ? kv : qv) + t * 128; const float v0 = arr[lane], v1 = arr[64 + lane];
      const float sc = (1.f / sqrtf(wave_sum(v0 * v0 + v1 * v1) + L2_EPS)) * (which ? 1.f : 0.08838834764831845f); arr[lane] = v0 * sc; arr[64 + lane] = v1 * sc; }
    __syncthreads();
    const int e = tid & 127, dq = tid >> 7;
    const float* sin_ = a.in[I_SGDN] + ((size_t)((l * NSB + b) * 4 + h) * 128 + 32 * dq) * 128 + e;
    float S[32];
#pragma unroll
    for (int i = 0; i < 32; ++i) S[i] = sin_[(size_t)i * 128];
    for (int t = 0; t < 4; ++t) {
        float ks = 0.f;
#pragma unroll
        for (int i = 0; i < 32; ++i) ks += kv[t * 128 + 32 * dq + i] * S[i];
        pa[dq * 128 + e] = ks; __syncthreads();
        const float kS = (pa[e] + pa[128 + e]) + (pa[256 + e] + pa[384 + e]);
        const float bt = bet[t], ge = gex[t], ve = vv[t * 128 + e]; float os = 0.f;
#pragma unroll
        for (int i = 0; i < 32; ++i) { const float ki = kv[t * 128 + 32 * dq + i]; S[i] = ge * (S[i] - bt * ki * kS) + bt * ki * ve; os += qv[t * 128 + 32 * dq + i] * S[i]; }
        pb[dq * 128 + e] = os; __syncthreads();
        if (dq == 0) ot[t * 128 + e] = (pb[e] + pb[128 + e]) + (pb[256 + e] + pb[384 + e]);
    }
    __syncthreads();
    if (wave < 4) { const int t = wave; const float o0 = ot[t * 128 + lane], o1 = ot[t * 128 + 64 + lane];
        const float rs = 1.f / sqrtf(wave_sum(o0 * o0 + o1 * o1) * (1.f / 128.f) + RMS_EPS);
        const bf16* zr = PROJ + (size_t)(m0 + t) * INWP + O_GZ + h * 128; const float* nw = a.in[I_GNW] + l * 128;
        bf16* mx = WSP(bf16, WS_MIX) + (size_t)(m0 + t) * MIXW + 1536 + h * 128;
        mx[lane] = f2bf(o0 * rs * nw[lane] * silu_f(bf2f(zr[lane]))); mx[64 + lane] = f2bf(o1 * rs * nw[64 + lane] * silu_f(bf2f(zr[64 + lane]))); }
    float* so = a.out + OUT_SGDN + ((size_t)((l * NSB + b) * 4 + h) * 128 + 32 * dq) * 128 + e;
#pragma unroll
    for (int i = 0; i < 32; ++i) so[(size_t)i * 128] = S[i];
}

__device__ __forceinline__ void gdn_prep_unit(int l, int u, unsigned char* lds, int tid) { ENTER();
    const int h = u & 3, c = (u >> 2) & 31, b = u >> 7, tok0 = b * SEQ + c * 64, q4 = lane >> 4, l15 = lane & 15;
    const bf16* PROJ = WSP(bf16, WS_PROJ);
    bf16* Ks = (bf16*)lds; bf16* KBs = (bf16*)(lds + 17408); bf16* Qs = (bf16*)(lds + 34816); bf16* VBT = (bf16*)(lds + 52224); bf16* KBGT = (bf16*)(lds + 70656); bf16* KDTs = (bf16*)(lds + 89088);
    float* Am = (float*)(lds + 107520); bf16* Ts = (bf16*)(lds + 124928); float* gcs = (float*)(lds + 134144); float* bts = gcs + 64;
    if (wave == 0) {
        const float rb = bf2f(PROJ[(size_t)(tok0 + lane) * INWP + O_GB + h]), ra = bf2f(PROJ[(size_t)(tok0 + lane) * INWP + O_GA + h]);
        const float gt = -__expf(a.in[I_GALOG][l * 4 + h]) * softplus_f(ra + a.in[I_GDTB][l * 4 + h]);
        gcs[lane] = wave_scan_incl(gt, lane); bts[lane] = sigmoid_f(rb);
    }
    __syncthreads();
    {
        const int cp = 2 * lane, r0 = 8 * wave; const float* cw = a.in[I_GCW] + (size_t)l * 4 * 1536; const float glast = gcs[63];
        f32x2 q[8], k[8], v[8];
        { unsigned rq[11], rk[11], rv[11];
          conv_load<8>(PROJ + (size_t)tok0 * INWP + O_GQKV + h * 128 + cp, r0, c == 0, rq); conv_load<8>(PROJ + (size_t)tok0 * INWP + O_GQKV + 512 + h * 128 + cp, r0, c == 0, rk);
          conv_load<8>(PROJ + (size_t)tok0 * INWP + O_GQKV + 1024 + h * 128 + cp, r0, c == 0, rv);
          conv_apply<8>(rq, cw + h * 128 + cp, nullptr, q); conv_apply<8>(rk, cw + 512 + h * 128 + cp, nullptr, k); conv_apply<8>(rv, cw + 1024 + h * 128 + cp, nullptr, v); }
        bf16* QG = WSP(bf16, WS_GQG) + (size_t)u * 8192;
#pragma unroll
        for (int i = 0; i < 8; ++i) { const int t = r0 + i;
            const float sq = 0.08838834764831845f / sqrtf(wave_sum(q[i].x * q[i].x + q[i].y * q[i].y) + L2_EPS), sk = 1.f / sqrtf(wave_sum(k[i].x * k[i].x + k[i].y * k[i].y) + L2_EPS);
            const float q0 = q[i].x * sq, q1 = q[i].y * sq, k0 = k[i].x * sk, k1 = k[i].y * sk, bt = bts[t], gc = gcs[t], eg = __expf(gc), ed = __expf(glast - gc);
            *(unsigned*)(Ks + t * 136 + cp) = pk2(k0, k1); *(unsigned*)(KBs + t * 136 + cp) = pk2(k0 * bt, k1 * bt); *(unsigned*)(Qs + t * 136 + cp) = pk2(q0, q1);
            VBT[cp * 72 + t] = f2bf(v[i].x * bt); VBT[(cp + 1) * 72 + t] = f2bf(v[i].y * bt);
            KBGT[cp * 72 + t] = f2bf(k0 * bt * eg); KBGT[(cp + 1) * 72 + t] = f2bf(k1 * bt * eg);
            KDTs[cp * 72 + t] = f2bf(k0 * ed); KDTs[(cp + 1) * 72 + t] = f2bf(k1 * ed);
            *(unsigned*)(QG + t * 128 + cp) = pk2(q0 * eg, q1 * eg); }
    }
    __syncthreads();
    bf16* ATT = WSP(bf16, WS_GATT) + (size_t)u * 4096;
    for (int item = wave; item < 26; item += 8) {
        if (item < 10) {
            const int tb = item >= 6 ? 3 : item >= 3 ? 2 : item >= 1 ? 1 : 0, sb = item - tb * (tb + 1) / 2;
            f32x4 acc = (f32x4){0.f, 0.f, 0.f, 0.f};
#pragma unroll
            for (int ks = 0; ks < 4; ++ks) acc = mfma16(frag16(KBs, 136, 16 * tb, 32 * ks, lane), frag16(Ks, 136, 16 * sb, 32 * ks, lane), acc);
            const int s = 16 * sb + l15; const float gs = gcs[s];
#pragma unroll
            for (int r = 0; r < 4; ++r) { const int t = 16 * tb + 4 * q4 + r; Am[t * 68 + s] = (s < t) ? acc[r] * __expf(fminf(gcs[t] - gs, 0.f)) : 0.f; }
        } else {
            const int j = item - 10, tb = j >> 2, sb = j & 3; f32x4 acc = (f32x4){0.f, 0.f, 0.f, 0.f};
            if (sb <= tb) {
#pragma unroll
                for (int ks = 0; ks < 4; ++ks) acc = mfma16(frag16(Ks, 136, 16 * sb, 32 * ks, lane), frag16(Qs, 136, 16 * tb, 32 * ks, lane), acc); }
            const int t = 16 * tb + l15, s0 = 16 * sb + 4 * q4; const float gt = gcs[t]; float vv[4];
#pragma unroll
            for (int r = 0; r < 4; ++r) vv[r] = (sb <= tb && s0 + r <= t) ? acc[r] * __expf(fminf(gt - gcs[s0 + r], 0.f)) : 0.f;
            u32x2 w; w.x = pk2(vv[0], vv[1]); w.y = pk2(vv[2], vv[3]); *(u32x2*)(ATT + t * 64 + s0) = w;
        }
    }
    __syncthreads();
#ifndef NOINV
    if (wave == 0) {
        float x[64]; int zo = 0; asm volatile("" : "+v"(zo)); const float* Amz = Am + zo;
#pragma unroll
        for (int i = 0; i < 64; ++i) { float acc = fmaxf(0.f, 1.f - fabsf((float)(i - lane)));
#pragma unroll
            for (int jj = 0; jj < (i + 3) / 4; ++jj) { const f32x4 av = *(const f32x4*)(Amz + i * 68 + 4 * jj);
#pragma unroll
                for (int e = 0; e < 4; ++e) if (4 * jj + e < i) acc -= av[e] * x[4 * jj + e]; }
            x[i] = acc; Ts[i * 72 + lane] = f2bf(acc); }
    }
#endif
    __syncthreads();
    {
        float* U = WSP(float, WS_GU) + (size_t)u * 8192; bf16* NW = WSP(bf16, WS_GNW) + (size_t)u * 8192;
#pragma unroll
        for (int tb = 0; tb < 4; ++tb) { f32x4 au = (f32x4){0.f, 0.f, 0.f, 0.f}, aw = au;
#pragma unroll
            for (int ks = 0; ks < 2; ++ks) { const bf16x8 bf = frag16(Ts, 72, 16 * tb, 32 * ks, lane); au = mfma16(frag16(VBT, 72, 16 * wave, 32 * ks, lane), bf, au); aw = mfma16(frag16(KBGT, 72, 16 * wave, 32 * ks, lane), bf, aw); }
            const int t = 16 * tb + l15, e0 = 16 * wave + 4 * q4;
            *(f32x4*)(U + t * 128 + e0) = au; u32x2 w; w.x = pk2(-aw[0], -aw[1]); w.y = pk2(-aw[2], -aw[3]); *(u32x2*)(NW + t * 128 + e0) = w; }
        bf16* KDT = WSP(bf16, WS_GKDT) + (size_t)u * 8192;
#pragma unroll
        for (int i = 0; i < 2; ++i) { const int id = tid + 512 * i, d = id >> 3, cc = id & 7; *(u32x4*)(KDT + d * 64 + 8 * cc) = *(const u32x4*)(KDTs + d * 72 + 8 * cc); }
        if (tid == 0) WSP(float, WS_GEG)[u] = __expf(gcs[63]);
    }
}

struct GdnPre { u32x4 nw[2], qg[2], kd[2], at; float u[16]; unsigned z[8]; float eg; };
__device__ __forceinline__ void gdn_load(unsigned char* ws, int b, int h, int c, int tid, int lane, int wave, GdnPre& p) {
    const int u = (b * 32 + c) * 4 + h, tok0 = b * SEQ + c * 64, q4 = lane >> 4, l15 = lane & 15, e0 = 16 * wave;
    const bf16* NW = WSP(bf16, WS_GNW) + (size_t)u * 8192; const bf16* QG = WSP(bf16, WS_GQG) + (size_t)u * 8192; const bf16* KDT = WSP(bf16, WS_GKDT) + (size_t)u * 8192;
    const bf16* ATT = WSP(bf16, WS_GATT) + (size_t)u * 4096; const float* U = WSP(float, WS_GU) + (size_t)u * 8192; const bf16* PROJ = WSP(bf16, WS_PROJ);
#pragma unroll
    for (int i = 0; i < 2; ++i) { const int id = tid + 512 * i, row = id >> 4, cc = id & 15, d = id >> 3, c8 = id & 7;
        p.nw[i] = *(const u32x4*)(NW + row * 128 + 8 * cc); p.qg[i] = *(const u32x4*)(QG + row * 128 + 8 * cc); p.kd[i] = *(const u32x4*)(KDT + d * 64 + 8 * c8); }
    p.at = *(const u32x4*)(ATT + (tid >> 3) * 64 + 8 * (tid & 7));
#pragma unroll
    for (int tb = 0; tb < 4; ++tb)
#pragma unroll
        for (int r = 0; r < 4; ++r) p.u[4 * tb + r] = U[(16 * tb + 4 * q4 + r) * 128 + e0 + l15];
#pragma unroll
    for (int i = 0; i < 8; ++i) p.z[i] = *(const unsigned*)(PROJ + (size_t)(tok0 + 8 * wave + i) * INWP + O_GZ + h * 128 + 2 * lane);
    p.eg = WSP(float, WS_GEG)[u];
}
__device__ __forceinline__ void gdn_chain_unit(int l, int unit, unsigned char* lds, int tid) { ENTER();
    const int h = unit & 3, b = unit >> 2, q4 = lane >> 4, l15 = lane & 15, e0 = 16 * wave;
    bf16* NWs = (bf16*)lds; bf16* QGs = (bf16*)(lds + 17408); bf16* KDs = (bf16*)(lds + 34816); bf16* ATs = (bf16*)(lds + 53248); float* Os = (float*)(lds + 62464);
    f32x4 sacc[8];
#pragma unroll
    for (int i = 0; i < 8; ++i) sacc[i] = (f32x4){0.f, 0.f, 0.f, 0.f};
    const float nw0 = a.in[I_GNW][l * 128 + 2 * lane], nw1 = a.in[I_GNW][l * 128 + 2 * lane + 1];
    GdnPre p; gdn_load(ws, b, h, 0, tid, lane, wave, p);
    for (int c = 0; c < 32; ++c) {
        const int tok0 = b * SEQ + c * 64;
#pragma unroll
        for (int i = 0; i < 2; ++i) { const int id = tid + 512 * i, row = id >> 4, cc = id & 15, d = id >> 3, c8 = id & 7;
            *(u32x4*)(NWs + row * 136 + 8 * cc) = p.nw[i]; *(u32x4*)(QGs + row * 136 + 8 * cc) = p.qg[i]; *(u32x4*)(KDs + d * 72 + 8 * c8) = p.kd[i]; }
        *(u32x4*)(ATs + (tid >> 3) * 72 + 8 * (tid & 7)) = p.at;
        float ucur[16]; unsigned zcur[8]; const float eg = p.eg;
#pragma unroll
        for (int i = 0; i < 16; ++i) ucur[i] = p.u[i];
#pragma unroll
        for (int i = 0; i < 8; ++i) zcur[i] = p.z[i];
        if (c + 1 < 32) gdn_load(ws, b, h, c + 1, tid, lane, wave, p);
        __syncthreads();
        bf16x8 sf[4];
#pragma unroll
        for (int ks = 0; ks < 4; ++ks) sf[ks] = accpair(sacc[2 * ks], sacc[2 * ks + 1]);
        f32x4 vn[4];
#pragma unroll
        for (int tb = 0; tb < 4; ++tb) { f32x4 acc = (f32x4){ucur[4 * tb], ucur[4 * tb + 1], ucur[4 * tb + 2], ucur[4 * tb + 3]};
#pragma unroll
            for (int ks = 0; ks < 4; ++ks) acc = mfma16(frag16p(NWs, 136, 16 * tb, 32 * ks, lane), sf[ks], acc);
            vn[tb] = acc; }
        const bf16x8 vf0 = accpair(vn[0], vn[1]), vf1 = accpair(vn[2], vn[3]);
#pragma unroll
        for (int tb = 0; tb < 4; ++tb) { f32x4 acc = (f32x4){0.f, 0.f, 0.f, 0.f};
#pragma unroll
            for (int ks = 0; ks < 4; ++ks) acc = mfma16(frag16p(QGs, 136, 16 * tb, 32 * ks, lane), sf[ks], acc);
            acc = mfma16(frag16p(ATs, 72, 16 * tb, 0, lane), vf0, acc); acc = mfma16(frag16p(ATs, 72, 16 * tb, 32, lane), vf1, acc);
#pragma unroll
            for (int r = 0; r < 4; ++r) Os[(16 * tb + 4 * q4 + r) * 132 + e0 + l15] = acc[r]; }
#pragma unroll
        for (int db = 0; db < 8; ++db) { f32x4 acc = sacc[db] * eg;
            acc = mfma16(frag16p(KDs, 72, 16 * db, 0, lane), vf0, acc); acc = mfma16(frag16p(KDs, 72, 16 * db, 32, lane), vf1, acc); sacc[db] = acc; }
        __syncthreads();
#pragma unroll
        for (int i = 0; i < 8; ++i) { const int t = 8 * wave + i; const f32x2 o = *(const f32x2*)(Os + t * 132 + 2 * lane);
            const float rs = 1.f / sqrtf(wave_sum(o.x * o.x + o.y * o.y) * (1.f / 128.f) + RMS_EPS); const unsigned z = zcur[i];
            *(unsigned*)(WSP(bf16, WS_MIX) + (size_t)(tok0 + t) * MIXW + 1536 + h * 128 + 2 * lane) = pk2(o.x * rs * nw0 * silu_f(bflo(z)), o.y * rs * nw1 * silu_f(bfhi(z))); }
        __syncthreads();
    }
    float* so = a.out + OUT_PGDN + (size_t)((l * NPB + b) * 4 + h) * 16384;
#pragma unroll
    for (int db = 0; db < 8; ++db)
#pragma unroll
        for (int r = 0; r < 4; ++r) so[(16 * db + 4 * q4 + r) * 128 + e0 + l15] = sacc[db][r];
}

struct SsdPre { u32x4 cs[4]; f32x4 hl[4]; f32x4 yi[4]; u32x2 z[4]; float ac, dl; };
__device__ __forceinline__ void ssd_load(unsigned char* ws, int b, int h, int c, int tid, int lane, int wave, SsdPre& p) {
    const int g = h >> 3, tok0 = b * SEQ + c * 128, q4 = lane >> 4, l15 = lane & 15, hp = tid >> 3, hn0 = (tid & 7) * 16, tok = tok0 + 16 * wave + l15;
    const bf16* CC = WSP(bf16, WS_CC); const float* ACUM = WSP(float, WS_ACUM); const float* YI = WSP(float, WS_YI); const bf16* PROJ = WSP(bf16, WS_PROJ);
    const float* hl = WSP(float, WS_HLOC) + (size_t)((b * 16 + c) * 16 + h) * 8192 + hp * 128 + hn0;
#pragma unroll
    for (int i = 0; i < 4; ++i) { const int id = tid + 512 * i, row = id >> 4, cc = id & 15; p.cs[i] = *(const u32x4*)(CC + (size_t)(tok0 + row) * 256 + g * 128 + 8 * cc); p.hl[i] = *(const f32x4*)(hl + 4 * i); }
    p.ac = ACUM[(size_t)tok * 16 + h]; p.dl = ACUM[(size_t)(tok0 + 127) * 16 + h];
#pragma unroll
    for (int pb = 0; pb < 4; ++pb) { const int p0 = 16 * pb + 4 * q4; p.yi[pb] = *(const f32x4*)(YI + (size_t)tok * 1024 + h * 64 + p0); p.z[pb] = *(const u32x2*)(PROJ + (size_t)tok * INWP + O_SSDZ + h * 64 + p0); }
}
__device__ __forceinline__ void ssd_chain_unit(int l, int unit, unsigned char* lds, int tid) { ENTER();
    const int h = unit & 15, b = unit >> 4, q4 = lane >> 4, l15 = lane & 15;
    bf16* YG = WSP(bf16, WS_YG); float* SSQ = WSP(float, WS_SSQ);
    bf16* Hs = (bf16*)lds; bf16* Cs = (bf16*)(lds + 17408);
    const int hp = tid >> 3, hn0 = (tid & 7) * 16;
    float H[16];
#pragma unroll
    for (int i = 0; i < 16; ++i) H[i] = 0.f;
    SsdPre p; ssd_load(ws, b, h, 0, tid, lane, wave, p);
    for (int c = 0; c < 16; ++c) {
        const int tok0 = b * SEQ + c * 128;
        { u32x4 w0, w1; w0.x = pk2(H[0], H[1]); w0.y = pk2(H[2], H[3]); w0.z = pk2(H[4], H[5]); w0.w = pk2(H[6], H[7]); w1.x = pk2(H[8], H[9]); w1.y = pk2(H[10], H[11]); w1.z = pk2(H[12], H[13]); w1.w = pk2(H[14], H[15]);
          *(u32x4*)(Hs + hp * 136 + hn0) = w0; *(u32x4*)(Hs + hp * 136 + hn0 + 8) = w1; }
#pragma unroll
        for (int i = 0; i < 4; ++i) { const int id = tid + 512 * i, row = id >> 4, cc = id & 15; *(u32x4*)(Cs + row * 136 + 8 * cc) = p.cs[i]; }
        f32x4 chl[4], cyi[4]; u32x2 cz[4]; const float ea = __expf(p.ac), dl = __expf(p.dl);
#pragma unroll
        for (int i = 0; i < 4; ++i) { chl[i] = p.hl[i]; cyi[i] = p.yi[i]; cz[i] = p.z[i]; }
        if (c + 1 < 16) ssd_load(ws, b, h, c + 1, tid, lane, wave, p);
        __syncthreads();
        {
            const int tok = tok0 + 16 * wave + l15; float ssq = 0.f;
#pragma unroll
            for (int pb = 0; pb < 4; ++pb) { f32x4 acc = (f32x4){0.f, 0.f, 0.f, 0.f};
#pragma unroll
                for (int ks = 0; ks < 4; ++ks) acc = mfma16(frag16(Hs, 136, 16 * pb, 32 * ks, lane), frag16(Cs, 136, 16 * wave, 32 * ks, lane), acc);
                const int p0 = 16 * pb + 4 * q4; const f32x4 yi = cyi[pb]; const u32x2 z = cz[pb];
                const float y0 = (yi.x + ea * acc[0]) * silu_f(bflo(z.x)), y1 = (yi.y + ea * acc[1]) * silu_f(bfhi(z.x)), y2 = (yi.z + ea * acc[2]) * silu_f(bflo(z.y)), y3 = (yi.w + ea * acc[3]) * silu_f(bfhi(z.y));
                ssq += (y0 * y0 + y1 * y1) + (y2 * y2 + y3 * y3);
                u32x2 w; w.x = pk2(y0, y1); w.y = pk2(y2, y3); *(u32x2*)(YG + (size_t)tok * 1024 + h * 64 + p0) = w; }
            ssq = row16_sum(ssq); ssq = half_sum(ssq);
            if (q4 == 0) SSQ[(size_t)tok * 16 + h] = ssq;
        }
#pragma unroll
        for (int i = 0; i < 4; ++i) { const f32x4 v = chl[i]; H[4 * i] = dl * H[4 * i] + v.x; H[4 * i + 1] = dl * H[4 * i + 1] + v.y; H[4 * i + 2] = dl * H[4 * i + 2] + v.z; H[4 * i + 3] = dl * H[4 * i + 3] + v.w; }
        __syncthreads();
    }
    float* ho = a.out + OUT_PSSD + (size_t)((l * NPB + b) * 16 + h) * 8192 + hp * 128 + hn0;
#pragma unroll
    for (int i = 0; i < 4; ++i) *(f32x4*)(ho + 4 * i) = (f32x4){H[4 * i], H[4 * i + 1], H[4 * i + 2], H[4 * i + 3]};
}

__device__ __forceinline__ void ssd_final_unit(int l, int unit, int tid) { ENTER();
    const bf16* YG = WSP(bf16, WS_YG); const float* SSQ = WSP(float, WS_SSQ); bf16* MIX = WSP(bf16, WS_MIX);
    const int m0 = unit * 32 + wave * 4;
    u32x4 w[4][2]; f32x4 sq[4][4];
#pragma unroll
    for (int i = 0; i < 4; ++i) {
#pragma unroll
        for (int g = 0; g < 2; ++g) w[i][g] = *(const u32x4*)(YG + (size_t)(m0 + i) * 1024 + g * 512 + 8 * lane);
#pragma unroll
        for (int j = 0; j < 4; ++j) sq[i][j] = *(const f32x4*)(SSQ + (size_t)(m0 + i) * 16 + 4 * j); }
    f32x4 n0[2], n1[2];
#pragma unroll
    for (int g = 0; g < 2; ++g) { n0[g] = *(const f32x4*)(a.in[I_SNW] + l * 1024 + g * 512 + 8 * lane); n1[g] = *(const f32x4*)(a.in[I_SNW] + l * 1024 + g * 512 + 8 * lane + 4); }
#pragma unroll
    for (int i = 0; i < 4; ++i)
#pragma unroll
        for (int g = 0; g < 2; ++g) { const f32x4 s0 = sq[i][2 * g], s1 = sq[i][2 * g + 1]; const float ss = ((s0.x + s0.y) + (s0.z + s0.w)) + ((s1.x + s1.y) + (s1.z + s1.w));
            const float rs = __builtin_amdgcn_rsqf(ss * (1.f / 512.f) + RMS_EPS); const u32x4 v = w[i][g];
            u32x4 o; o.x = pk2(bflo(v.x) * rs * n0[g].x, bfhi(v.x) * rs * n0[g].y); o.y = pk2(bflo(v.y) * rs * n0[g].z, bfhi(v.y) * rs * n0[g].w);
            o.z = pk2(bflo(v.z) * rs * n1[g].x, bfhi(v.z) * rs * n1[g].y); o.w = pk2(bflo(v.w) * rs * n1[g].z, bfhi(v.w) * rs * n1[g].w);
            *(u32x4*)(MIX + (size_t)(m0 + i) * MIXW + g * 512 + 8 * lane) = o; }
}

__device__ __forceinline__ void attn_unit(int l, int unit, unsigned char* lds, int tid) { ENTER();
    const int qb = 7 - (unit >> 6), bh = unit & 63, b = bh >> 3, h = bh & 7, r32 = lane & 31, hh = lane >> 5;
    const bf16* Q = WSP(bf16, WS_Q); const bf16* KK = WSP(bf16, WS_KK); const bf16* VT = WSP(bf16, WS_VT); const float* RC = WSP(float, WS_ROPECS);
    bf16* Ks = (bf16*)lds; bf16* VTs = (bf16*)(lds + 13312);
    const int qrow = 256 * qb + 32 * wave + r32, tok = b * SEQ + qrow;
    bf16x8 qf[6];
    {
        const bf16* qp = Q + (size_t)tok * 768 + h * 96 + 8 * hh;
#pragma unroll
        for (int ks = 0; ks < 4; ++ks) { const u32x4 w = *(const u32x4*)(qp + 16 * ks); u32x4 o;
            o.x = pk2(bflo(w.x) * ATT_SC, bfhi(w.x) * ATT_SC); o.y = pk2(bflo(w.y) * ATT_SC, bfhi(w.y) * ATT_SC); o.z = pk2(bflo(w.z) * ATT_SC, bfhi(w.z) * ATT_SC); o.w = pk2(bflo(w.w) * ATT_SC, bfhi(w.w) * ATT_SC);
            qf[ks] = __builtin_bit_cast(bf16x8, o); }
        const u32x4 w1 = *(const u32x4*)(qp + 64), w2 = *(const u32x4*)(qp + 80);
        const f32x4 c0 = *(const f32x4*)(RC + (size_t)tok * 32 + 8 * hh), c1 = *(const f32x4*)(RC + (size_t)tok * 32 + 8 * hh + 4), s0 = *(const f32x4*)(RC + (size_t)tok * 32 + 16 + 8 * hh), s1 = *(const f32x4*)(RC + (size_t)tok * 32 + 16 + 8 * hh + 4);
        float x1[8] = {bflo(w1.x), bfhi(w1.x), bflo(w1.y), bfhi(w1.y), bflo(w1.z), bfhi(w1.z), bflo(w1.w), bfhi(w1.w)};
        float x2[8] = {bflo(w2.x), bfhi(w2.x), bflo(w2.y), bfhi(w2.y), bflo(w2.z), bfhi(w2.z), bflo(w2.w), bfhi(w2.w)};
        float cc[8] = {c0.x, c0.y, c0.z, c0.w, c1.x, c1.y, c1.z, c1.w}, sn[8] = {s0.x, s0.y, s0.z, s0.w, s1.x, s1.y, s1.z, s1.w};
        float o1[8], o2[8];
#pragma unroll
        for (int i = 0; i < 8; ++i) { o1[i] = (x1[i] * cc[i] - x2[i] * sn[i]) * ATT_SC; o2[i] = (x2[i] * cc[i] + x1[i] * sn[i]) * ATT_SC; }
        u32x4 p1, p2; p1.x = pk2(o1[0], o1[1]); p1.y = pk2(o1[2], o1[3]); p1.z = pk2(o1[4], o1[5]); p1.w = pk2(o1[6], o1[7]); p2.x = pk2(o2[0], o2[1]); p2.y = pk2(o2[2], o2[3]); p2.z = pk2(o2[4], o2[5]); p2.w = pk2(o2[6], o2[7]);
        qf[4] = __builtin_bit_cast(bf16x8, p1); qf[5] = __builtin_bit_cast(bf16x8, p2);
    }
    f32x16 o0, o1;
#pragma unroll
    for (int r = 0; r < 16; ++r) { o0[r] = 0.f; o1[r] = 0.f; }
    float m = -1e30f, lsum = 0.f;
    const int KT = 4 * qb + 4;
    const int kr0 = tid / 12, kc0 = tid % 12, kr1 = (tid + 512) / 12, kc1 = (tid + 512) % 12, vr = tid >> 3, vc = tid & 7;
    const bf16* kbase = KK + (size_t)(b * SEQ) * 768 + h * 96; const bf16* vbase = VT + (size_t)(h * 64 + vr) * NP + b * SEQ + 8 * vc;
    u32x4 kreg0 = *(const u32x4*)(kbase + (size_t)kr0 * 768 + 8 * kc0), kreg1 = (u32x4){0u, 0u, 0u, 0u}, vreg = *(const u32x4*)(vbase);
    if (tid < 256) kreg1 = *(const u32x4*)(kbase + (size_t)kr1 * 768 + 8 * kc1);
    for (int kt = 0; kt < KT; ++kt) {
        const int key0 = 64 * kt;
        __syncthreads();
        *(u32x4*)(Ks + kr0 * 104 + 8 * kc0) = kreg0; if (tid < 256) *(u32x4*)(Ks + kr1 * 104 + 8 * kc1) = kreg1; *(u32x4*)(VTs + vr * 72 + 8 * vc) = vreg;
        if (kt + 1 < KT) { kreg0 = *(const u32x4*)(kbase + (size_t)(key0 + 64 + kr0) * 768 + 8 * kc0); if (tid < 256) kreg1 = *(const u32x4*)(kbase + (size_t)(key0 + 64 + kr1) * 768 + 8 * kc1); vreg = *(const u32x4*)(vbase + key0 + 64); }
        __syncthreads();
        if (key0 <= 256 * qb + 32 * wave + 31) {
            f32x16 s0, s1;
#pragma unroll
            for (int r = 0; r < 16; ++r) { s0[r] = 0.f; s1[r] = 0.f; }
#pragma unroll
            for (int ks = 0; ks < 6; ++ks) { const bf16x8 a0 = *(const bf16x8*)(Ks + r32 * 104 + 16 * ks + 8 * hh), a1 = *(const bf16x8*)(Ks + (32 + r32) * 104 + 16 * ks + 8 * hh);
                s0 = mfma32(a0, qf[ks], s0); s1 = mfma32(a1, qf[ks], s1); }
            if (key0 + 63 > 256 * qb + 32 * wave) {
#pragma unroll
                for (int r = 0; r < 16; ++r) { const int key = key0 + (r & 3) + 8 * (r >> 2) + 4 * hh; if (key > qrow) s0[r] = -1e30f; if (key + 32 > qrow) s1[r] = -1e30f; } }
            float mx = s0[0];
#pragma unroll
            for (int r = 1; r < 16; ++r) mx = fmaxf(mx, s0[r]);
#pragma unroll
            for (int r = 0; r < 16; ++r) mx = fmaxf(mx, s1[r]);
            mx = half_max(mx);
            const float mn = fmaxf(m, mx), alpha = __builtin_amdgcn_exp2f(m - mn); m = mn;
            float ps = 0.f;
#pragma unroll
            for (int r = 0; r < 16; ++r) { s0[r] = __builtin_amdgcn_exp2f(s0[r] - mn); s1[r] = __builtin_amdgcn_exp2f(s1[r] - mn); ps += s0[r] + s1[r]; }
            ps = half_sum(ps); lsum = lsum * alpha + ps;
#pragma unroll
            for (int r = 0; r < 16; ++r) { o0[r] *= alpha; o1[r] *= alpha; }
            bf16x8 pf[4];
#pragma unroll
            for (int s2 = 0; s2 < 2; ++s2) { u32x4 w;
                w.x = pk2(s0[8 * s2], s0[8 * s2 + 1]); w.y = pk2(s0[8 * s2 + 2], s0[8 * s2 + 3]); w.z = pk2(s0[8 * s2 + 4], s0[8 * s2 + 5]); w.w = pk2(s0[8 * s2 + 6], s0[8 * s2 + 7]); pf[s2] = __builtin_bit_cast(bf16x8, w);
                w.x = pk2(s1[8 * s2], s1[8 * s2 + 1]); w.y = pk2(s1[8 * s2 + 2], s1[8 * s2 + 3]); w.z = pk2(s1[8 * s2 + 4], s1[8 * s2 + 5]); w.w = pk2(s1[8 * s2 + 6], s1[8 * s2 + 7]); pf[2 + s2] = __builtin_bit_cast(bf16x8, w); }
#pragma unroll
            for (int kk = 0; kk < 4; ++kk) {
                const bf16* vp0 = VTs + r32 * 72 + 16 * kk + 4 * hh; const bf16* vp1 = vp0 + 32 * 72;
                const bf16x4 l0 = *(const bf16x4*)vp0, h0 = *(const bf16x4*)(vp0 + 8), l1 = *(const bf16x4*)vp1, h1 = *(const bf16x4*)(vp1 + 8);
                o0 = mfma32((bf16x8){l0[0], l0[1], l0[2], l0[3], h0[0], h0[1], h0[2], h0[3]}, pf[kk], o0);
                o1 = mfma32((bf16x8){l1[0], l1[1], l1[2], l1[3], h1[0], h1[1], h1[2], h1[3]}, pf[kk], o1); }
        }
    }
    {
        const float inv = 1.f / lsum; const bf16* gp = WSP(bf16, WS_PROJ) + (size_t)tok * INWP + O_GATE + h * 64; bf16* mp = WSP(bf16, WS_MIX) + (size_t)tok * MIXW + 1024 + h * 64;
#pragma unroll
        for (int rr = 0; rr < 4; ++rr) { const int d0 = 8 * rr + 4 * hh;
            { const u32x2 gz = *(const u32x2*)(gp + d0); u32x2 w; w.x = pk2(o0[4 * rr] * inv * silu_f(bflo(gz.x)), o0[4 * rr + 1] * inv * silu_f(bfhi(gz.x))); w.y = pk2(o0[4 * rr + 2] * inv * silu_f(bflo(gz.y)), o0[4 * rr + 3] * inv * silu_f(bfhi(gz.y))); *(u32x2*)(mp + d0) = w; }
            { const u32x2 gz = *(const u32x2*)(gp + 32 + d0); u32x2 w; w.x = pk2(o1[4 * rr] * inv * silu_f(bflo(gz.x)), o1[4 * rr + 1] * inv * silu_f(bfhi(gz.x))); w.y = pk2(o1[4 * rr + 2] * inv * silu_f(bflo(gz.y)), o1[4 * rr + 3] * inv * silu_f(bfhi(gz.y))); *(u32x2*)(mp + 32 + d0) = w; } }
    }
}

struct DecRegs { f32x4 L[2][4]; f32x4 R; };
__device__ __forceinline__ void dec_load(const CAS KArgs& a, unsigned char* ws, int l, int b, int sp, int j, int tid, DecRegs& d) {
    if (j < 16) {
        const int page = ((const int*)a.in[I_PT])[b * NPAGES + 8 * sp + (j >> 1)]; const int key0 = (j & 1) * 64;
        const float* lat = a.in[I_CLAT] + ((size_t)(l * NPHYS + page) * PAGE + key0) * 256; const float* rp = a.in[I_CROPE] + ((size_t)(l * NPHYS + page) * PAGE + key0) * 32;
#pragma unroll
        for (int g2 = 0; g2 < 2; ++g2) { const int gi = tid + 512 * g2, kq = gi >> 6, dq = gi & 63;
#pragma unroll
            for (int i = 0; i < 4; ++i) d.L[g2][i] = __builtin_nontemporal_load((const f32x4*)(lat + (size_t)(4 * kq + i) * 256 + 4 * dq)); }
        d.R = __builtin_nontemporal_load((const f32x4*)(rp + (size_t)(tid >> 3) * 32 + 4 * (tid & 7)));
    } else {
        const bf16* ck = WSP(bf16, WS_CKVN) + (size_t)(NP + 4 * b) * 256; const bf16* kr = WSP(bf16, WS_KROPE) + (size_t)(NP + 4 * b) * 32;
#pragma unroll
        for (int g2 = 0; g2 < 2; ++g2) { const int gi = tid + 512 * g2, kq = gi >> 6, dq = gi & 63;
#pragma unroll
            for (int i = 0; i < 4; ++i) { f32x4 v = (f32x4){0.f, 0.f, 0.f, 0.f}; if (kq == 0) { const u32x2 w = *(const u32x2*)(ck + i * 256 + 4 * dq); v = (f32x4){bflo(w.x), bfhi(w.x), bflo(w.y), bfhi(w.y)}; } d.L[g2][i] = v; } }
        f32x4 v = (f32x4){0.f, 0.f, 0.f, 0.f}; if ((tid >> 3) < 4) { const u32x2 w = *(const u32x2*)(kr + (tid >> 3) * 32 + 4 * (tid & 7)); v = (f32x4){bflo(w.x), bfhi(w.x), bflo(w.y), bfhi(w.y)}; } d.R = v;
    }
}
__device__ __forceinline__ void dec_store(const DecRegs& d, bf16* Kb, int tid) {
#pragma unroll
    for (int g2 = 0; g2 < 2; ++g2) { const int gi = tid + 512 * g2, kq = gi >> 6, dq = gi & 63;
#pragma unroll
        for (int i = 0; i < 4; ++i) { u32x2 w; w.x = pk2(d.L[g2][i].x, d.L[g2][i].y); w.y = pk2(d.L[g2][i].z, d.L[g2][i].w); *(u32x2*)(Kb + (4 * kq + i) * 296 + 4 * dq) = w; } }
    { u32x2 w; w.x = pk2(d.R.x, d.R.y); w.y = pk2(d.R.z, d.R.w); *(u32x2*)(Kb + (tid >> 3) * 296 + 256 + 4 * (tid & 7)) = w; }
}
__device__ __forceinline__ void decode_unit(int l, int unit, unsigned char* lds, int tid) { ENTER();
    const int sp = unit & 15, b = unit >> 4, r32 = lane & 31, hh = lane >> 5;
    bf16* Qs = (bf16*)lds; bf16* Kbuf = (bf16*)(lds + 18944);
    {
        const int row = tid >> 4, t = row >> 3, hq = row & 7, c0 = (tid & 15) * 16;
        const bf16* src = WSP(bf16, WS_QLAT) + (size_t)(4 * b + t) * 2048 + hq * 256 + c0;
#pragma unroll
        for (int i = 0; i < 2; ++i) { const u32x4 w = *(const u32x4*)(src + 8 * i); u32x4 o;
            o.x = pk2(bflo(w.x) * ATT_SC, bfhi(w.x) * ATT_SC); o.y = pk2(bflo(w.y) * ATT_SC, bfhi(w.y) * ATT_SC); o.z = pk2(bflo(w.z) * ATT_SC, bfhi(w.z) * ATT_SC); o.w = pk2(bflo(w.w) * ATT_SC, bfhi(w.w) * ATT_SC);
            *(u32x4*)(Qs + row * 296 + c0 + 8 * i) = o; }
        const int i = tid & 15, tr = NP + 4 * b + t; const bf16* qr = WSP(bf16, WS_Q) + (size_t)tr * 768 + hq * 96 + 64; const float* RC = WSP(float, WS_ROPECS) + (size_t)tr * 32;
        const float x1 = bf2f(qr[i]), x2 = bf2f(qr[16 + i]), c = RC[i], s = RC[16 + i];
        Qs[row * 296 + 256 + i] = f2bf((x1 * c - x2 * s) * ATT_SC); Qs[row * 296 + 272 + i] = f2bf((x2 * c + x1 * s) * ATT_SC);
    }
    const int nt = 16 + (sp == 15 ? 1 : 0);
    DecRegs d; dec_load(a, ws, l, b, sp, 0, tid, d);
    dec_store(d, Kbuf, tid);
    dec_load(a, ws, l, b, sp, 1, tid, d);
    __syncthreads();
    bf16x8 qf[18];
#pragma unroll
    for (int ks = 0; ks < 18; ++ks) qf[ks] = *(const bf16x8*)(Qs + r32 * 296 + 16 * ks + 8 * hh);
    f32x16 oacc;
#pragma unroll
    for (int r = 0; r < 16; ++r) oacc[r] = 0.f;
    float m = -1e30f, lsum = 0.f;
    for (int j = 0; j < nt; ++j) {
        const bf16* Ks = Kbuf + (j & 1) * (64 * 296);
        f32x16 s0, s1;
#pragma unroll
        for (int r = 0; r < 16; ++r) { s0[r] = 0.f; s1[r] = 0.f; }
#pragma unroll
        for (int ks = 0; ks < 18; ++ks) { const bf16x8 a0 = *(const bf16x8*)(Ks + r32 * 296 + 16 * ks + 8 * hh), a1 = *(const bf16x8*)(Ks + (32 + r32) * 296 + 16 * ks + 8 * hh);
            s0 = mfma32(a0, qf[ks], s0); s1 = mfma32(a1, qf[ks], s1); }
        if (j == 16) { const int tq = r32 >> 3;
#pragma unroll
            for (int r = 0; r < 16; ++r) { const int kl = (r & 3) + 8 * (r >> 2) + 4 * hh; if (!(kl < 4 && kl <= tq)) s0[r] = -1e30f; s1[r] = -1e30f; } }
        float mx = s0[0];
#pragma unroll
        for (int r = 1; r < 16; ++r) mx = fmaxf(mx, s0[r]);
#pragma unroll
        for (int r = 0; r < 16; ++r) mx = fmaxf(mx, s1[r]);
        mx = half_max(mx);
        const float mn = fmaxf(m, mx), alpha = __builtin_amdgcn_exp2f(m - mn); m = mn;
        float ps = 0.f;
#pragma unroll
        for (int r = 0; r < 16; ++r) { s0[r] = __builtin_amdgcn_exp2f(s0[r] - mn); s1[r] = __builtin_amdgcn_exp2f(s1[r] - mn); ps += s0[r] + s1[r]; }
        ps = half_sum(ps); lsum = lsum * alpha + ps;
#pragma unroll
        for (int r = 0; r < 16; ++r) oacc[r] *= alpha;
        bf16x8 pf[4];
#pragma unroll
        for (int s2 = 0; s2 < 2; ++s2) { u32x4 w;
            w.x = pk2(s0[8 * s2], s0[8 * s2 + 1]); w.y = pk2(s0[8 * s2 + 2], s0[8 * s2 + 3]); w.z = pk2(s0[8 * s2 + 4], s0[8 * s2 + 5]); w.w = pk2(s0[8 * s2 + 6], s0[8 * s2 + 7]); pf[s2] = __builtin_bit_cast(bf16x8, w);
            w.x = pk2(s1[8 * s2], s1[8 * s2 + 1]); w.y = pk2(s1[8 * s2 + 2], s1[8 * s2 + 3]); w.z = pk2(s1[8 * s2 + 4], s1[8 * s2 + 5]); w.w = pk2(s1[8 * s2 + 6], s1[8 * s2 + 7]); pf[2 + s2] = __builtin_bit_cast(bf16x8, w); }
#pragma unroll
        for (int kk = 0; kk < 4; ++kk) {
            const bf16* vp = Ks + (16 * kk + 4 * hh) * 296 + 32 * wave + r32;
            const bf16x8 va = (bf16x8){(short)vp[0], (short)vp[296], (short)vp[2 * 296], (short)vp[3 * 296], (short)vp[8 * 296], (short)vp[9 * 296], (short)vp[10 * 296], (short)vp[11 * 296]};
            oacc = mfma32(va, pf[kk], oacc); }
        if (j + 1 < nt) { dec_store(d, Kbuf + ((j + 1) & 1) * (64 * 296), tid); if (j + 2 < nt) dec_load(a, ws, l, b, sp, j + 2, tid, d); }
        __syncthreads();
    }
    float* po = WSP(float, WS_PARTO) + ((size_t)(b * 16 + sp) * 32 + r32) * 256 + 32 * wave + 4 * hh;
#pragma unroll
    for (int rr = 0; rr < 4; ++rr) *(f32x4*)(po + 8 * rr) = (f32x4){oacc[4 * rr], oacc[4 * rr + 1], oacc[4 * rr + 2], oacc[4 * rr + 3]};
    if (wave == 0 && hh == 0) { float* pm = WSP(float, WS_PARTML) + ((size_t)(b * 16 + sp) * 32 + r32) * 2; pm[0] = m; pm[1] = lsum; }
}
__device__ __forceinline__ void combine_unit(int l, int u, unsigned char* lds, int tid) { ENTER();
    const int b = u >> 2, t = u & 3;
    float* olat = (float*)lds; float* wts = olat + 2048;
    const float* PO = WSP(float, WS_PARTO) + (size_t)b * 16 * 32 * 256; const float* PM = WSP(float, WS_PARTML) + (size_t)b * 16 * 32 * 2;
    if (tid < 8) { const int q = t * 8 + tid; float M = -1e30f;
        for (int sp = 0; sp < 16; ++sp) M = fmaxf(M, PM[(sp * 32 + q) * 2]);
        float L = 0.f;
        for (int sp = 0; sp < 16; ++sp) { const float w = __builtin_amdgcn_exp2f(PM[(sp * 32 + q) * 2] - M); L += PM[(sp * 32 + q) * 2 + 1] * w; wts[tid * 16 + sp] = w; }
        const float il = 1.f / L;
        for (int sp = 0; sp < 16; ++sp) wts[tid * 16 + sp] *= il; }
    __syncthreads();
    { const int d = tid & 255, h2 = tid >> 8;
#pragma unroll
        for (int hi = 0; hi < 4; ++hi) { const int hq = 4 * h2 + hi, q = t * 8 + hq; float acc = 0.f;
#pragma unroll
            for (int sp = 0; sp < 16; ++sp) acc += PO[((size_t)sp * 32 + q) * 256 + d] * wts[hq * 16 + sp];
            olat[hq * 256 + d] = acc; } }
    __syncthreads();
    {
        const int hq = tid >> 6; const bf16* wr = WSP(bf16, WS_WUV) + (size_t)l * 512 * 256 + (size_t)tid * 256; const float* ol = olat + hq * 256; float acc = 0.f;
#pragma unroll 8
        for (int c = 0; c < 32; ++c) { const u32x4 w = *(const u32x4*)(wr + 8 * c); const f32x4 o0 = *(const f32x4*)(ol + 8 * c), o1 = *(const f32x4*)(ol + 8 * c + 4);
            acc += (bflo(w.x) * o0.x + bfhi(w.x) * o0.y) + (bflo(w.y) * o0.z + bfhi(w.y) * o0.w) + (bflo(w.z) * o1.x + bfhi(w.z) * o1.y) + (bflo(w.w) * o1.z + bfhi(w.w) * o1.w); }
        const int tr = NP + 4 * b + t; const float gz = bf2f(WSP(bf16, WS_PROJ)[(size_t)tr * INWP + O_GATE + tid]);
        WSP(bf16, WS_MIX)[(size_t)tr * MIXW + 1024 + tid] = f2bf(acc * silu_f(gz));
    }
}


__device__ __forceinline__ void tiny_out_unit(int l, int tile, unsigned char* lds, int tid) { ENTER();
    __syncthreads();
    const bf16* WoT = WSP(bf16, WS_WOUT) + (size_t)l * DM * MIXW;
    const int r0 = NP + 16 * (tile >> 5), c0 = 32 * (tile & 31), q4 = lane >> 4, l15 = lane & 15;
    const bf16* ap = WSP(bf16, WS_MIX) + (size_t)(r0 + l15) * MIXW + 256 * wave + 8 * q4; const bf16* bp = WoT + (size_t)(c0 + l15) * MIXW + 256 * wave + 8 * q4;
    f32x4 acc0 = (f32x4){0.f, 0.f, 0.f, 0.f}, acc1 = acc0;
#pragma unroll
    for (int ks = 0; ks < 8; ++ks) { const bf16x8 af = *(const bf16x8*)(ap + 32 * ks); acc0 = mfma16(af, *(const bf16x8*)(bp + 32 * ks), acc0); acc1 = mfma16(af, *(const bf16x8*)(bp + (size_t)16 * MIXW + 32 * ks), acc1); }
    float* part = (float*)lds;
#pragma unroll
    for (int r = 0; r < 4; ++r) { part[(wave * 16 + 4 * q4 + r) * 32 + l15] = acc0[r]; part[(wave * 16 + 4 * q4 + r) * 32 + 16 + l15] = acc1[r]; }
    __syncthreads();
    const int row = tid >> 5, col = tid & 31; float s = 0.f;
#pragma unroll
    for (int w = 0; w < 8; ++w) s += part[(w * 16 + row) * 32 + col];
    const size_t o = (size_t)(r0 + row) * DM + c0 + col; WSP(float, WS_Y)[o] = s + ALPHA * WSP(float, WS_XF)[o];
}
__device__ __forceinline__ void ln_phase(int l, int tid, int bid, int G) { ENTER();
    const float* lg = a.in[I_LNG] + l * DM; const float* lb = a.in[I_LNB] + l * DM;
    const int NGW = G * NWAVES;
    for (int m = bid * NWAVES + wave; m < MT; m += 2 * NGW) {
        const int m2 = (m + NGW < MT) ? m + NGW : m;
        const float* yr = WSP(float, WS_Y) + (size_t)m * DM; const float* yr2 = WSP(float, WS_Y) + (size_t)m2 * DM;
        if (l == 0) ln_row2(yr, yr2, lg, lb, WSP(float, WS_XF) + (size_t)m * DM, WSP(bf16, WS_XN) + (size_t)m * DM, WSP(float, WS_XF) + (size_t)m2 * DM, WSP(bf16, WS_XN) + (size_t)m2 * DM, lane);
        else ln_row2(yr, yr2, lg, lb, (m < NP) ? a.out + OUT_YP + (size_t)m * DM : a.out + OUT_YS + (size_t)(m - NP) * DM, nullptr, (m2 < NP) ? a.out + OUT_YP + (size_t)m2 * DM : a.out + OUT_YS + (size_t)(m2 - NP) * DM, nullptr, lane);
    }
}

constexpr int NPH = 15;
#ifndef PHM
#define PHM 0xFFFF
#endif
#ifndef UM
#define UM 0xFFFF
#endif
#ifndef DUP
#define DUP 0
#endif
#ifndef UDUP
#define UDUP 0
#endif
#ifndef UM2
#define UM2 0xFFFF
#endif
#define REPS(bit) (((DUP) & (bit)) ? 2 : 1)
__global__ void __launch_bounds__(NTHR, 2) hymba_fwd(KArgs a_unused) {
    extern __shared__ __attribute__((aligned(16))) unsigned char lds[];
    const int tid = threadIdx.x, lane = tid & 63, wave = __builtin_amdgcn_readfirstlane(tid >> 6), bid = blockIdx.x, G = gridDim.x;
    const CAS KArgs* kp_ = (const CAS KArgs*)__builtin_amdgcn_kernarg_segment_ptr(); const CAS KArgs& a = *kp_; unsigned char* ws = a.ws;
#define FRESH() asm volatile("" : "+s"(ws))
    volatile unsigned* MISC = (volatile unsigned*)(lds + MISC_OFF);
    if (tid < 64) MISC[tid] = 0u;
    __syncthreads();
    unsigned* ctl = (unsigned*)(a.ws + WS_CTL);
    const int lo = a.ph_lo, hi = a.ph_hi;
    XcdBarrier bar; bar.bar = ctl + CW_BAR; bar.x = 0; bar.st = nullptr;
    if (hi - lo > 1) bar = xcd_barrier_post(ctl + CW_BAR, (volatile LAS unsigned*)(lds + MISC_OFF + 32));
    volatile unsigned* slot = MISC + 16;
#define IN(k) (lo <= (k) && (k) < hi)
#define SEAM(k) do { if (IN(k) && IN((k) + 1)) xcd_barrier(bar); } while (0)
    if (IN(0) && (PHM & 1)) { for (int rep = 0; rep < REPS(1); ++rep) { if (rep) xcd_barrier(bar); ph_prologue(lds, tid, bid, G); } }
    SEAM(0);
    for (int l = 0; l < 2; ++l) {
        const int P = 1 + 7 * l;
        if (IN(P) && (PHM & 2)) for (int rep = 0; rep < REPS(2); ++rep) { if (rep) xcd_barrier(bar); FRESH();
            pg8::Gemm g{WSP(bf16, WS_XN), WSP(bf16, WS_WIN) + (size_t)l * INWP * DM, MP, INWP, DM, DM, DM}; pg8::StaticOrder S; S.init(MP, INWP, G, bid);
            pg8::EpiBf16 E{WSP(bf16, WS_PROJ), INWP, 0};
            pg8::gemm_phase<pg8::EpiBf16, pg8::StaticOrder, true, true>((PG8_LAS unsigned char*)lds, g, S, E);
        }
        SEAM(P);
        if (IN(P + 1) && (PHM & 4)) for (int rep = 0; rep < REPS(4); ++rep) { if (rep) xcd_barrier(bar);
            unsigned* ctr = ctl + CW_Q + 64 * (2 * l + 8 * rep); const int um = rep ? (UM2) : (UM);
            for (;;) { int u = q_next(ctr, slot, tid);
                if (u < 256) { if (um & 1) { ssd_s1_unit(l, u, lds, tid); if (UDUP & 1) { __syncthreads(); ssd_s1_unit(l, u, lds, tid); } } continue; } u -= 256;
                if (u < 1024) { if (um & 2) { gdn_prep_unit(l, u, lds, tid); if (UDUP & 2) { __syncthreads(); gdn_prep_unit(l, u, lds, tid); } } continue; } u -= 1024;
                if (u < 64) { if (um & 4) ssd_sample_unit(l, u, lds, tid); continue; } u -= 64;
                if (u < 128) { if (um & 8) gdn_sample_unit(l, u, lds, tid); continue; } u -= 128;
                if (u < 516) { if (um & 16) e1_unit(l, u, tid); continue; }
                break; }
        }
        SEAM(P + 1);
        if (IN(P + 2) && (PHM & 8)) for (int rep = 0; rep < REPS(8); ++rep) { if (rep) xcd_barrier(bar); FRESH();
            { pg8::Gemm g{WSP(bf16, WS_CQN), WSP(bf16, WS_WUQ) + (size_t)l * 768 * 384, MP, 768, 384, 384, 384}; pg8::StaticOrder S; S.init(MP, 768, G, bid);
              pg8::EpiBf16 E{WSP(bf16, WS_Q), 768, 0}; pg8::gemm_phase<pg8::EpiBf16, pg8::StaticOrder, true, true>((PG8_LAS unsigned char*)lds, g, S, E); }
            { pg8::Gemm g{WSP(bf16, WS_CKVN), WSP(bf16, WS_WUK) + (size_t)l * 512 * 256, NP, 512, 256, 256, 256}; pg8::StaticOrder S; S.init(NP, 512, G, (bid + G - 195 % G) % G);
              pg8::EpiBf16 E{WSP(bf16, WS_KK), 768, 1}; pg8::gemm_phase<pg8::EpiBf16, pg8::StaticOrder, true, true>((PG8_LAS unsigned char*)lds, g, S, E); }
            { pg8::Gemm g{WSP(bf16, WS_WUV) + (size_t)l * 512 * 256, WSP(bf16, WS_CKVN), 512, NP, 256, 256, 256}; pg8::StaticOrder S; S.init(512, NP, G, (bid + G - 67 % G) % G);
              pg8::EpiBf16 E{WSP(bf16, WS_VT), NP, 0}; pg8::gemm_phase<pg8::EpiBf16, pg8::StaticOrder, true, true>((PG8_LAS unsigned char*)lds, g, S, E); }
            { pg8::Gemm g{WSP(bf16, WS_CQN) + (size_t)NP * 384, WSP(bf16, WS_WABS) + (size_t)l * 2048 * 384, 256, 2048, 384, 384, 384}; pg8::StaticOrder S; S.init(256, 2048, G, (bid + G - 195 % G) % G);
              pg8::EpiBf16 E{WSP(bf16, WS_QLAT), 2048, 0}; pg8::gemm_phase<pg8::EpiBf16, pg8::StaticOrder, true, true>((PG8_LAS unsigned char*)lds, g, S, E); }
        }
        SEAM(P + 2);
        if (IN(P + 3) && (PHM & 16)) for (int rep = 0; rep < REPS(16); ++rep) { if (rep) xcd_barrier(bar);
            unsigned* ctr = ctl + CW_Q + 64 * (2 * l + 1 + 8 * rep); const int um = rep ? (UM2) : (UM);
            for (;;) { int u = q_next(ctr, slot, tid);
                if (u < 32) { if (um & 32) { gdn_chain_unit(l, u, lds, tid); if (UDUP & 32) { __syncthreads(); gdn_chain_unit(l, u, lds, tid); } } continue; } u -= 32;
                if (u < 128) { if (um & 64) { ssd_chain_unit(l, u, lds, tid); if (UDUP & 64) { __syncthreads(); ssd_chain_unit(l, u, lds, tid); } } continue; } u -= 128;
                if (u < 1024) { if (u & 1) { if (um & 128) { decode_unit(l, u >> 1, lds, tid); if (UDUP & 128) { __syncthreads(); decode_unit(l, u >> 1, lds, tid); } } } else if (um & 256) { attn_unit(l, u >> 1, lds, tid); if (UDUP & 256) { __syncthreads(); attn_unit(l, u >> 1, lds, tid); } } continue; }
                break; }
        }
        SEAM(P + 3);
        if (IN(P + 4) && (PHM & 32)) for (int rep = 0; rep < REPS(32); ++rep) { if (rep) xcd_barrier(bar);
            for (int u = bid; u < 640; u += G) { if (u < 128) { __syncthreads(); combine_unit(l, u, lds, tid); } else ssd_final_unit(l, u - 128, tid); }
        }
        SEAM(P + 4);
        if (IN(P + 5) && (PHM & 64)) for (int rep = 0; rep < REPS(64); ++rep) { if (rep) xcd_barrier(bar); FRESH();
            const bf16* WoT = WSP(bf16, WS_WOUT) + (size_t)l * DM * MIXW;
            { pg8::Gemm g{WSP(bf16, WS_MIX), WoT, NP, DM, MIXW, MIXW, MIXW}; pg8::StaticOrder S; S.init(NP, DM, G, bid);
              pg8::EpiF32Res E{WSP(float, WS_Y), WSP(float, WS_XF), DM, ALPHA}; pg8::gemm_phase<pg8::EpiF32Res, pg8::StaticOrder, false, true>((PG8_LAS unsigned char*)lds, g, S, E); }
            for (int tile = bid; tile < 256; tile += G) tiny_out_unit(l, tile, lds, tid);
        }
        SEAM(P + 5);
        if (IN(P + 6) && (PHM & 128)) for (int rep = 0; rep < REPS(128); ++rep) { if (rep) xcd_barrier(bar); FRESH();
            ln_phase(l, tid, bid, G);
        }
        if (l == 0) SEAM(P + 6);
    }
#undef IN
#undef SEAM
}

#ifndef MK_ONE_LAUNCH
#define MK_ONE_LAUNCH 1
#endif
extern "C" void kernel_launch(void* const* d_in, const int* in_sizes, int n_in, void* d_out, int out_size, void* d_ws, size_t ws_size, hipStream_t stream) {
    static int grid = 0;
    if (grid == 0) {
        if (n_in != N_IN || (size_t)out_size != OUT_END || ws_size < WS_END) { fprintf(stderr, "kernel_launch: unexpected shapes: n_in %d out %d ws %zu\n", n_in, out_size, ws_size); grid = -1; return; }
        int dev = 0, cus = 0;
        if (hipGetDevice(&dev) != hipSuccess || hipDeviceGetAttribute(&cus, hipDeviceAttributeMultiprocessorCount, dev) != hipSuccess) { grid = -1; return; }
        if (hipFuncSetAttribute((const void*)hymba_fwd, hipFuncAttributeMaxDynamicSharedMemorySize, LDS_BYTES) != hipSuccess) { fprintf(stderr, "kernel_launch: hipFuncSetAttribute failed\n"); grid = -1; return; }
        int per_cu = 0; (void)hipOccupancyMaxActiveBlocksPerMultiprocessor(&per_cu, (const void*)hymba_fwd, NTHR, LDS_BYTES); (void)hipGetLastError();
        grid = cus > 256 ? 256 : cus;
    }
    if (grid < 0) return;
    (void)hipMemsetAsync((char*)d_ws + WS_CTL, 0, CTL_ZERO_BYTES, stream);
    KArgs a{};
    for (int i = 0; i < N_IN; ++i) a.in[i] = (const float*)d_in[i];
    a.out = (float*)d_out; a.ws = (unsigned char*)d_ws;
#if MK_ONE_LAUNCH
    a.ph_lo = 0; a.ph_hi = NPH;
    hipLaunchKernelGGL(hymba_fwd, dim3(grid), dim3(NTHR), LDS_BYTES, stream, a);
#else
    for (int p = 0; p < NPH; ++p) { a.ph_lo = p; a.ph_hi = p + 1; hipLaunchKernelGGL(hymba_fwd, dim3(grid), dim3(NTHR), LDS_BYTES, stream, a); }
#endif
}
```

Before: 2.045 ms.

## Tile absorbed-weight precompute, pipeline GDN chain and MLA loads, reorder work queue

Replaces the per-element dot-product loop that builds the absorbed MLA weight with an LDS-tiled block computation. Splits the GDN chain prefetch into three staged loads interleaved with the MFMA phases, and software-pipelines LDS fragment reads behind sched_barriers. The prompt MLA attention gets double-buffered K/V tiles with one barrier per iteration, and the sample attention batches its K fragment loads. Also hoists the conv loads ahead of the barrier in gdn_prep, splits an accumulation into four partial sums, and moves the sample units to the front of the work queue. These changes add register and LDS pressure and more explicit waitcnt control.

Measured after the change: 1.979 ms. 3.2% less time.

```diff
diff --git a/kernel.hip b/kernel.hip
--- a/kernel.hip
+++ b/kernel.hip
@@ -389,14 +389,25 @@
         if (r < IT_UK) { tr_item(a.in[I_WUK] + (size_t)l * 256 * 512, 256, 512, 512, WSP(bf16, WS_WUK) + (size_t)l * 512 * 256, scr, r, lane); continue; } r -= IT_UK;
         tr_item(a.in[I_WUV] + (size_t)l * 256 * 512, 256, 512, 512, WSP(bf16, WS_WUV) + (size_t)l * 512 * 256, scr, r, lane);
     }
-    for (int e = gt; e < 2 * 2048 * 384; e += NGT) {
-        const int k = e % 384, n = (e / 384) % 2048, l = e / (384 * 2048), h = n >> 8, r = n & 255;
-        const float* pq = a.in[I_WUQ] + ((size_t)l * 384 + k) * 768 + h * 96; const float* pk = a.in[I_WUK] + ((size_t)l * 256 + r) * 512 + h * 64;
-        float s = 0.f;
-#pragma unroll 4
-        for (int d = 0; d < 64; d += 4) { const f32x4 x = *(const f32x4*)(pq + d), y = *(const f32x4*)(pk + d); s += x.x * y.x + x.y * y.y + x.z * y.z + x.w * y.w; }
-        WSP(bf16, WS_WABS)[e] = f2bf(s);
-    }
+    __syncthreads();
+    { float* qs = (float*)(lds + 69632); float* ks = qs + 64 * 65;
+      for (int tile = bid; tile < 2 * 8 * 4 * 6; tile += G) {
+        const int kb = tile % 6, rb = (tile / 6) % 4, h = (tile / 24) % 8, l = tile / 192;
+        for (int e = tid; e < 64 * 16; e += NTHR) { const int row = e >> 4, c4 = (e & 15) * 4;
+            const f32x4 x = *(const f32x4*)(a.in[I_WUQ] + ((size_t)l * 384 + 64 * kb + row) * 768 + h * 96 + c4), y = *(const f32x4*)(a.in[I_WUK] + ((size_t)l * 256 + 64 * rb + row) * 512 + h * 64 + c4);
+            float* pq = qs + row * 65 + c4; pq[0] = x.x; pq[1] = x.y; pq[2] = x.z; pq[3] = x.w; float* pk = ks + row * 65 + c4; pk[0] = y.x; pk[1] = y.y; pk[2] = y.z; pk[3] = y.w; }
+        __syncthreads();
+        { const int kk = tid & 63, r0 = tid >> 6; float acc[8];
+#pragma unroll
+          for (int j = 0; j < 8; ++j) acc[j] = 0.f;
+          for (int d = 0; d < 64; ++d) { const float qv = qs[kk * 65 + d];
+#pragma unroll
+              for (int j = 0; j < 8; ++j) acc[j] += qv * ks[(r0 + 8 * j) * 65 + d]; }
+          bf16* o = WSP(bf16, WS_WABS) + ((size_t)l * 2048 + h * 256 + 64 * rb) * 384 + 64 * kb + kk;
+#pragma unroll
+          for (int j = 0; j < 8; ++j) o[(size_t)(r0 + 8 * j) * 384] = f2bf(acc[j]); }
+        __syncthreads();
+      } }
     for (int e = gt; e < MT * 16; e += NGT) {
         const int i = e & 15, m = e >> 4; const int pos = (m < NP) ? (m & (SEQ - 1)) : (PASTL + ((m - NP) & 3));
         const float inv = powf(10000.f, -(float)i * (1.f / 16.f)); const float ang = (float)pos * inv;
@@ -715,6 +726,10 @@
     const bf16* PROJ = WSP(bf16, WS_PROJ);
     bf16* Ks = (bf16*)lds; bf16* KBs = (bf16*)(lds + 17408); bf16* Qs = (bf16*)(lds + 34816); bf16* VBT = (bf16*)(lds + 52224); bf16* KBGT = (bf16*)(lds + 70656); bf16* KDTs = (bf16*)(lds + 89088);
     float* Am = (float*)(lds + 107520); bf16* Ts = (bf16*)(lds + 124928); float* gcs = (float*)(lds + 134144); float* bts = gcs + 64;
+    const int cp = 2 * lane, r0 = 8 * wave;
+    unsigned rq[11], rk[11], rv[11];
+    conv_load<8>(PROJ + (size_t)tok0 * INWP + O_GQKV + h * 128 + cp, r0, c == 0, rq); conv_load<8>(PROJ + (size_t)tok0 * INWP + O_GQKV + 512 + h * 128 + cp, r0, c == 0, rk);
+    conv_load<8>(PROJ + (size_t)tok0 * INWP + O_GQKV + 1024 + h * 128 + cp, r0, c == 0, rv);
     if (wave == 0) {
         const float rb = bf2f(PROJ[(size_t)(tok0 + lane) * INWP + O_GB + h]), ra = bf2f(PROJ[(size_t)(tok0 + lane) * INWP + O_GA + h]);
         const float gt = -__expf(a.in[I_GALOG][l * 4 + h]) * softplus_f(ra + a.in[I_GDTB][l * 4 + h]);
@@ -722,12 +737,9 @@
     }
     __syncthreads();
     {
-        const int cp = 2 * lane, r0 = 8 * wave; const float* cw = a.in[I_GCW] + (size_t)l * 4 * 1536; const float glast = gcs[63];
+        const float* cw = a.in[I_GCW] + (size_t)l * 4 * 1536; const float glast = gcs[63];
         f32x2 q[8], k[8], v[8];
-        { unsigned rq[11], rk[11], rv[11];
-          conv_load<8>(PROJ + (size_t)tok0 * INWP + O_GQKV + h * 128 + cp, r0, c == 0, rq); conv_load<8>(PROJ + (size_t)tok0 * INWP + O_GQKV + 512 + h * 128 + cp, r0, c == 0, rk);
-          conv_load<8>(PROJ + (size_t)tok0 * INWP + O_GQKV + 1024 + h * 128 + cp, r0, c == 0, rv);
-          conv_apply<8>(rq, cw + h * 128 + cp, nullptr, q); conv_apply<8>(rk, cw + 512 + h * 128 + cp, nullptr, k); conv_apply<8>(rv, cw + 1024 + h * 128 + cp, nullptr, v); }
+        conv_apply<8>(rq, cw + h * 128 + cp, nullptr, q); conv_apply<8>(rk, cw + 512 + h * 128 + cp, nullptr, k); conv_apply<8>(rv, cw + 1024 + h * 128 + cp, nullptr, v);
         bf16* QG = WSP(bf16, WS_GQG) + (size_t)u * 8192;
 #pragma unroll
         for (int i = 0; i < 8; ++i) { const int t = r0 + i;
@@ -766,11 +778,12 @@
     if (wave == 0) {
         float x[64]; int zo = 0; asm volatile("" : "+v"(zo)); const float* Amz = Am + zo;
 #pragma unroll
-        for (int i = 0; i < 64; ++i) { float acc = fmaxf(0.f, 1.f - fabsf((float)(i - lane)));
+        for (int i = 0; i < 64; ++i) { f32x4 a4 = (f32x4){fmaxf(0.f, 1.f - fabsf((float)(i - lane))), 0.f, 0.f, 0.f};
 #pragma unroll
             for (int jj = 0; jj < (i + 3) / 4; ++jj) { const f32x4 av = *(const f32x4*)(Amz + i * 68 + 4 * jj);
 #pragma unroll
-                for (int e = 0; e < 4; ++e) if (4 * jj + e < i) acc -= av[e] * x[4 * jj + e]; }
+                for (int e = 0; e < 4; ++e) if (4 * jj + e < i) a4[e] -= av[e] * x[4 * jj + e]; }
+            const float acc = (a4[0] + a4[1]) + (a4[2] + a4[3]);
             x[i] = acc; Ts[i * 72 + lane] = f2bf(acc); }
     }
 #endif
@@ -791,21 +804,26 @@
 }
 
 struct GdnPre { u32x4 nw[2], qg[2], kd[2], at; float u[16]; unsigned z[8]; float eg; };
-__device__ __forceinline__ void gdn_load(unsigned char* ws, int b, int h, int c, int tid, int lane, int wave, GdnPre& p) {
-    const int u = (b * 32 + c) * 4 + h, tok0 = b * SEQ + c * 64, q4 = lane >> 4, l15 = lane & 15, e0 = 16 * wave;
-    const bf16* NW = WSP(bf16, WS_GNW) + (size_t)u * 8192; const bf16* QG = WSP(bf16, WS_GQG) + (size_t)u * 8192; const bf16* KDT = WSP(bf16, WS_GKDT) + (size_t)u * 8192;
-    const bf16* ATT = WSP(bf16, WS_GATT) + (size_t)u * 4096; const float* U = WSP(float, WS_GU) + (size_t)u * 8192; const bf16* PROJ = WSP(bf16, WS_PROJ);
+__device__ __forceinline__ void gdn_load_a(unsigned char* ws, int b, int h, int c, int tid, GdnPre& p) {
+    const int u = (b * 32 + c) * 4 + h;
+    const bf16* NW = WSP(bf16, WS_GNW) + (size_t)u * 8192; const bf16* QG = WSP(bf16, WS_GQG) + (size_t)u * 8192; const bf16* KDT = WSP(bf16, WS_GKDT) + (size_t)u * 8192; const bf16* ATT = WSP(bf16, WS_GATT) + (size_t)u * 4096;
 #pragma unroll
     for (int i = 0; i < 2; ++i) { const int id = tid + 512 * i, row = id >> 4, cc = id & 15, d = id >> 3, c8 = id & 7;
         p.nw[i] = *(const u32x4*)(NW + row * 128 + 8 * cc); p.qg[i] = *(const u32x4*)(QG + row * 128 + 8 * cc); p.kd[i] = *(const u32x4*)(KDT + d * 64 + 8 * c8); }
     p.at = *(const u32x4*)(ATT + (tid >> 3) * 64 + 8 * (tid & 7));
+    p.eg = WSP(float, WS_GEG)[u];
+}
+__device__ __forceinline__ void gdn_load_u(unsigned char* ws, int b, int h, int c, int lane, int wave, GdnPre& p) {
+    const int u = (b * 32 + c) * 4 + h, q4 = lane >> 4, l15 = lane & 15, e0 = 16 * wave; const float* U = WSP(float, WS_GU) + (size_t)u * 8192;
 #pragma unroll
     for (int tb = 0; tb < 4; ++tb)
 #pragma unroll
         for (int r = 0; r < 4; ++r) p.u[4 * tb + r] = U[(16 * tb + 4 * q4 + r) * 128 + e0 + l15];
+}
+__device__ __forceinline__ void gdn_load_z(unsigned char* ws, int b, int h, int c, int lane, int wave, GdnPre& p) {
+    const int tok0 = b * SEQ + c * 64; const bf16* PROJ = WSP(bf16, WS_PROJ);
 #pragma unroll
     for (int i = 0; i < 8; ++i) p.z[i] = *(const unsigned*)(PROJ + (size_t)(tok0 + 8 * wave + i) * INWP + O_GZ + h * 128 + 2 * lane);
-    p.eg = WSP(float, WS_GEG)[u];
 }
 __device__ __forceinline__ void gdn_chain_unit(int l, int unit, unsigned char* lds, int tid) { ENTER();
     const int h = unit & 3, b = unit >> 2, q4 = lane >> 4, l15 = lane & 15, e0 = 16 * wave;
@@ -814,47 +832,90 @@
 #pragma unroll
     for (int i = 0; i < 8; ++i) sacc[i] = (f32x4){0.f, 0.f, 0.f, 0.f};
     const float nw0 = a.in[I_GNW][l * 128 + 2 * lane], nw1 = a.in[I_GNW][l * 128 + 2 * lane + 1];
-    GdnPre p; gdn_load(ws, b, h, 0, tid, lane, wave, p);
+    GdnPre p; gdn_load_a(ws, b, h, 0, tid, p); gdn_load_u(ws, b, h, 0, lane, wave, p); gdn_load_z(ws, b, h, 0, lane, wave, p);
+#define SB() __builtin_amdgcn_sched_barrier(0)
     for (int c = 0; c < 32; ++c) {
         const int tok0 = b * SEQ + c * 64;
+        asm volatile("s_waitcnt vmcnt(0)" ::: "memory");
 #pragma unroll
         for (int i = 0; i < 2; ++i) { const int id = tid + 512 * i, row = id >> 4, cc = id & 15, d = id >> 3, c8 = id & 7;
             *(u32x4*)(NWs + row * 136 + 8 * cc) = p.nw[i]; *(u32x4*)(QGs + row * 136 + 8 * cc) = p.qg[i]; *(u32x4*)(KDs + d * 72 + 8 * c8) = p.kd[i]; }
         *(u32x4*)(ATs + (tid >> 3) * 72 + 8 * (tid & 7)) = p.at;
-        float ucur[16]; unsigned zcur[8]; const float eg = p.eg;
-#pragma unroll
-        for (int i = 0; i < 16; ++i) ucur[i] = p.u[i];
-#pragma unroll
-        for (int i = 0; i < 8; ++i) zcur[i] = p.z[i];
-        if (c + 1 < 32) gdn_load(ws, b, h, c + 1, tid, lane, wave, p);
+        float eg = p.eg; asm volatile("" : "+v"(eg));
+#pragma unroll
+        for (int i = 0; i < 16; ++i) asm volatile("" : "+v"(p.u[i]));
+#pragma unroll
+        for (int i = 0; i < 8; ++i) asm volatile("" : "+v"(p.z[i]));
+        asm volatile("" ::: "memory");
+        if (c + 1 < 32) gdn_load_a(ws, b, h, c + 1, tid, p);
         __syncthreads();
         bf16x8 sf[4];
 #pragma unroll
         for (int ks = 0; ks < 4; ++ks) sf[ks] = accpair(sacc[2 * ks], sacc[2 * ks + 1]);
         f32x4 vn[4];
-#pragma unroll
-        for (int tb = 0; tb < 4; ++tb) { f32x4 acc = (f32x4){ucur[4 * tb], ucur[4 * tb + 1], ucur[4 * tb + 2], ucur[4 * tb + 3]};
-#pragma unroll
-            for (int ks = 0; ks < 4; ++ks) acc = mfma16(frag16p(NWs, 136, 16 * tb, 32 * ks, lane), sf[ks], acc);
-            vn[tb] = acc; }
+        {
+            bf16x8 fa[4], fb[4];
+#pragma unroll
+            for (int ks = 0; ks < 4; ++ks) fa[ks] = frag16p(NWs, 136, 0, 32 * ks, lane);
+#pragma unroll
+            for (int tb = 0; tb < 4; ++tb) {
+                if (tb + 1 < 4) {
+#pragma unroll
+                    for (int ks = 0; ks < 4; ++ks) fb[ks] = frag16p(NWs, 136, 16 * (tb + 1), 32 * ks, lane); }
+                SB();
+                f32x4 acc = (f32x4){p.u[4 * tb], p.u[4 * tb + 1], p.u[4 * tb + 2], p.u[4 * tb + 3]};
+#pragma unroll
+                for (int ks = 0; ks < 4; ++ks) acc = mfma16(fa[ks], sf[ks], acc);
+                vn[tb] = acc; SB();
+#pragma unroll
+                for (int ks = 0; ks < 4; ++ks) fa[ks] = fb[ks]; }
+        }
         const bf16x8 vf0 = accpair(vn[0], vn[1]), vf1 = accpair(vn[2], vn[3]);
-#pragma unroll
-        for (int tb = 0; tb < 4; ++tb) { f32x4 acc = (f32x4){0.f, 0.f, 0.f, 0.f};
-#pragma unroll
-            for (int ks = 0; ks < 4; ++ks) acc = mfma16(frag16p(QGs, 136, 16 * tb, 32 * ks, lane), sf[ks], acc);
-            acc = mfma16(frag16p(ATs, 72, 16 * tb, 0, lane), vf0, acc); acc = mfma16(frag16p(ATs, 72, 16 * tb, 32, lane), vf1, acc);
-#pragma unroll
-            for (int r = 0; r < 4; ++r) Os[(16 * tb + 4 * q4 + r) * 132 + e0 + l15] = acc[r]; }
-#pragma unroll
-        for (int db = 0; db < 8; ++db) { f32x4 acc = sacc[db] * eg;
-            acc = mfma16(frag16p(KDs, 72, 16 * db, 0, lane), vf0, acc); acc = mfma16(frag16p(KDs, 72, 16 * db, 32, lane), vf1, acc); sacc[db] = acc; }
+        asm volatile("" ::: "memory"); if (c + 1 < 32) gdn_load_u(ws, b, h, c + 1, lane, wave, p);
+        {
+            bf16x8 fa[6], fb[6];
+#pragma unroll
+            for (int ks = 0; ks < 4; ++ks) fa[ks] = frag16p(QGs, 136, 0, 32 * ks, lane);
+            fa[4] = frag16p(ATs, 72, 0, 0, lane); fa[5] = frag16p(ATs, 72, 0, 32, lane);
+#pragma unroll
+            for (int tb = 0; tb < 4; ++tb) {
+                if (tb + 1 < 4) {
+#pragma unroll
+                    for (int ks = 0; ks < 4; ++ks) fb[ks] = frag16p(QGs, 136, 16 * (tb + 1), 32 * ks, lane);
+                    fb[4] = frag16p(ATs, 72, 16 * (tb + 1), 0, lane); fb[5] = frag16p(ATs, 72, 16 * (tb + 1), 32, lane); }
+                SB();
+                f32x4 acc = (f32x4){0.f, 0.f, 0.f, 0.f};
+#pragma unroll
+                for (int ks = 0; ks < 4; ++ks) acc = mfma16(fa[ks], sf[ks], acc);
+                acc = mfma16(fa[4], vf0, acc); acc = mfma16(fa[5], vf1, acc);
+#pragma unroll
+                for (int r = 0; r < 4; ++r) Os[(16 * tb + 4 * q4 + r) * 132 + e0 + l15] = acc[r];
+                SB();
+#pragma unroll
+                for (int ks = 0; ks < 6; ++ks) fa[ks] = fb[ks]; }
+        }
+        {
+            bf16x8 fa[4], fb[4];
+            fa[0] = frag16p(KDs, 72, 0, 0, lane); fa[1] = frag16p(KDs, 72, 0, 32, lane); fa[2] = frag16p(KDs, 72, 16, 0, lane); fa[3] = frag16p(KDs, 72, 16, 32, lane);
+#pragma unroll
+            for (int dp = 0; dp < 4; ++dp) {
+                if (dp + 1 < 4) { fb[0] = frag16p(KDs, 72, 32 * (dp + 1), 0, lane); fb[1] = frag16p(KDs, 72, 32 * (dp + 1), 32, lane); fb[2] = frag16p(KDs, 72, 32 * (dp + 1) + 16, 0, lane); fb[3] = frag16p(KDs, 72, 32 * (dp + 1) + 16, 32, lane); }
+                SB();
+                f32x4 a0 = sacc[2 * dp] * eg, a1 = sacc[2 * dp + 1] * eg;
+                a0 = mfma16(fa[0], vf0, a0); a1 = mfma16(fa[2], vf0, a1); a0 = mfma16(fa[1], vf1, a0); a1 = mfma16(fa[3], vf1, a1);
+                sacc[2 * dp] = a0; sacc[2 * dp + 1] = a1; SB();
+#pragma unroll
+                for (int ks = 0; ks < 4; ++ks) fa[ks] = fb[ks]; }
+        }
         __syncthreads();
 #pragma unroll
         for (int i = 0; i < 8; ++i) { const int t = 8 * wave + i; const f32x2 o = *(const f32x2*)(Os + t * 132 + 2 * lane);
-            const float rs = 1.f / sqrtf(wave_sum(o.x * o.x + o.y * o.y) * (1.f / 128.f) + RMS_EPS); const unsigned z = zcur[i];
+            const float rs = __builtin_amdgcn_rsqf(wave_sum(o.x * o.x + o.y * o.y) * (1.f / 128.f) + RMS_EPS); const unsigned z = p.z[i];
             *(unsigned*)(WSP(bf16, WS_MIX) + (size_t)(tok0 + t) * MIXW + 1536 + h * 128 + 2 * lane) = pk2(o.x * rs * nw0 * silu_f(bflo(z)), o.y * rs * nw1 * silu_f(bfhi(z))); }
+        asm volatile("" ::: "memory"); if (c + 1 < 32) gdn_load_z(ws, b, h, c + 1, lane, wave, p);
         __syncthreads();
     }
+#undef SB
     float* so = a.out + OUT_PGDN + (size_t)((l * NPB + b) * 4 + h) * 16384;
 #pragma unroll
     for (int db = 0; db < 8; ++db)
@@ -970,19 +1031,26 @@
     const bf16* kbase = KK + (size_t)(b * SEQ) * 768 + h * 96; const bf16* vbase = VT + (size_t)(h * 64 + vr) * NP + b * SEQ + 8 * vc;
     u32x4 kreg0 = *(const u32x4*)(kbase + (size_t)kr0 * 768 + 8 * kc0), kreg1 = (u32x4){0u, 0u, 0u, 0u}, vreg = *(const u32x4*)(vbase);
     if (tid < 256) kreg1 = *(const u32x4*)(kbase + (size_t)kr1 * 768 + 8 * kc1);
+    *(u32x4*)(Ks + kr0 * 104 + 8 * kc0) = kreg0; if (tid < 256) *(u32x4*)(Ks + kr1 * 104 + 8 * kc1) = kreg1; *(u32x4*)(VTs + vr * 72 + 8 * vc) = vreg;
+    if (1 < KT) { kreg0 = *(const u32x4*)(kbase + (size_t)(64 + kr0) * 768 + 8 * kc0); if (tid < 256) kreg1 = *(const u32x4*)(kbase + (size_t)(64 + kr1) * 768 + 8 * kc1); vreg = *(const u32x4*)(vbase + 64); }
+    __syncthreads();
     for (int kt = 0; kt < KT; ++kt) {
-        const int key0 = 64 * kt;
-        __syncthreads();
-        *(u32x4*)(Ks + kr0 * 104 + 8 * kc0) = kreg0; if (tid < 256) *(u32x4*)(Ks + kr1 * 104 + 8 * kc1) = kreg1; *(u32x4*)(VTs + vr * 72 + 8 * vc) = vreg;
-        if (kt + 1 < KT) { kreg0 = *(const u32x4*)(kbase + (size_t)(key0 + 64 + kr0) * 768 + 8 * kc0); if (tid < 256) kreg1 = *(const u32x4*)(kbase + (size_t)(key0 + 64 + kr1) * 768 + 8 * kc1); vreg = *(const u32x4*)(vbase + key0 + 64); }
-        __syncthreads();
+        const int key0 = 64 * kt; const bf16* Kc = Ks + (kt & 1) * 11264; const bf16* Vc = VTs + (kt & 1) * 11264;
         if (key0 <= 256 * qb + 32 * wave + 31) {
+            bf16x8 ka[12];
+#pragma unroll
+            for (int ks = 0; ks < 6; ++ks) { ka[2 * ks] = *(const bf16x8*)(Kc + r32 * 104 + 16 * ks + 8 * hh); ka[2 * ks + 1] = *(const bf16x8*)(Kc + (32 + r32) * 104 + 16 * ks + 8 * hh); }
+            __builtin_amdgcn_sched_barrier(0);
             f32x16 s0, s1;
 #pragma unroll
             for (int r = 0; r < 16; ++r) { s0[r] = 0.f; s1[r] = 0.f; }
 #pragma unroll
-            for (int ks = 0; ks < 6; ++ks) { const bf16x8 a0 = *(const bf16x8*)(Ks + r32 * 104 + 16 * ks + 8 * hh), a1 = *(const bf16x8*)(Ks + (32 + r32) * 104 + 16 * ks + 8 * hh);
-                s0 = mfma32(a0, qf[ks], s0); s1 = mfma32(a1, qf[ks], s1); }
+            for (int ks = 0; ks < 6; ++ks) { s0 = mfma32(ka[2 * ks], qf[ks], s0); s1 = mfma32(ka[2 * ks + 1], qf[ks], s1); }
+            bf16x4 vl[8], vh[8];
+#pragma unroll
+            for (int kk = 0; kk < 4; ++kk) { const bf16* vp0 = Vc + r32 * 72 + 16 * kk + 4 * hh; const bf16* vp1 = vp0 + 32 * 72;
+                vl[2 * kk] = *(const bf16x4*)vp0; vh[2 * kk] = *(const bf16x4*)(vp0 + 8); vl[2 * kk + 1] = *(const bf16x4*)vp1; vh[2 * kk + 1] = *(const bf16x4*)(vp1 + 8); }
+            __builtin_amdgcn_sched_barrier(0);
             if (key0 + 63 > 256 * qb + 32 * wave) {
 #pragma unroll
                 for (int r = 0; r < 16; ++r) { const int key = key0 + (r & 3) + 8 * (r >> 2) + 4 * hh; if (key > qrow) s0[r] = -1e30f; if (key + 32 > qrow) s1[r] = -1e30f; } }
@@ -1006,11 +1074,16 @@
                 w.x = pk2(s1[8 * s2], s1[8 * s2 + 1]); w.y = pk2(s1[8 * s2 + 2], s1[8 * s2 + 3]); w.z = pk2(s1[8 * s2 + 4], s1[8 * s2 + 5]); w.w = pk2(s1[8 * s2 + 6], s1[8 * s2 + 7]); pf[2 + s2] = __builtin_bit_cast(bf16x8, w); }
 #pragma unroll
             for (int kk = 0; kk < 4; ++kk) {
-                const bf16* vp0 = VTs + r32 * 72 + 16 * kk + 4 * hh; const bf16* vp1 = vp0 + 32 * 72;
-                const bf16x4 l0 = *(const bf16x4*)vp0, h0 = *(const bf16x4*)(vp0 + 8), l1 = *(const bf16x4*)vp1, h1 = *(const bf16x4*)(vp1 + 8);
+                const bf16x4 l0 = vl[2 * kk], h0 = vh[2 * kk], l1 = vl[2 * kk + 1], h1 = vh[2 * kk + 1];
                 o0 = mfma32((bf16x8){l0[0], l0[1], l0[2], l0[3], h0[0], h0[1], h0[2], h0[3]}, pf[kk], o0);
                 o1 = mfma32((bf16x8){l1[0], l1[1], l1[2], l1[3], h1[0], h1[1], h1[2], h1[3]}, pf[kk], o1); }
         }
+        if (kt + 1 < KT) {
+            bf16* Kn = Ks + ((kt + 1) & 1) * 11264; bf16* Vn = VTs + ((kt + 1) & 1) * 11264;
+            *(u32x4*)(Kn + kr0 * 104 + 8 * kc0) = kreg0; if (tid < 256) *(u32x4*)(Kn + kr1 * 104 + 8 * kc1) = kreg1; *(u32x4*)(Vn + vr * 72 + 8 * vc) = vreg;
+            if (kt + 2 < KT) { kreg0 = *(const u32x4*)(kbase + (size_t)(key0 + 128 + kr0) * 768 + 8 * kc0); if (tid < 256) kreg1 = *(const u32x4*)(kbase + (size_t)(key0 + 128 + kr1) * 768 + 8 * kc1); vreg = *(const u32x4*)(vbase + key0 + 128); }
+        }
+        __syncthreads();
     }
     {
         const float inv = 1.f / lsum; const bf16* gp = WSP(bf16, WS_PROJ) + (size_t)tok * INWP + O_GATE + h * 64; bf16* mp = WSP(bf16, WS_MIX) + (size_t)tok * MIXW + 1024 + h * 64;
@@ -1079,8 +1152,14 @@
 #pragma unroll
         for (int r = 0; r < 16; ++r) { s0[r] = 0.f; s1[r] = 0.f; }
 #pragma unroll
-        for (int ks = 0; ks < 18; ++ks) { const bf16x8 a0 = *(const bf16x8*)(Ks + r32 * 296 + 16 * ks + 8 * hh), a1 = *(const bf16x8*)(Ks + (32 + r32) * 296 + 16 * ks + 8 * hh);
-            s0 = mfma32(a0, qf[ks], s0); s1 = mfma32(a1, qf[ks], s1); }
+        for (int g3 = 0; g3 < 6; ++g3) {
+            bf16x8 ka[6];
+#pragma unroll
+            for (int kq = 0; kq < 3; ++kq) { const int ks = 3 * g3 + kq; ka[2 * kq] = *(const bf16x8*)(Ks + r32 * 296 + 16 * ks + 8 * hh); ka[2 * kq + 1] = *(const bf16x8*)(Ks + (32 + r32) * 296 + 16 * ks + 8 * hh); }
+            __builtin_amdgcn_sched_barrier(0);
+#pragma unroll
+            for (int kq = 0; kq < 3; ++kq) { s0 = mfma32(ka[2 * kq], qf[3 * g3 + kq], s0); s1 = mfma32(ka[2 * kq + 1], qf[3 * g3 + kq], s1); }
+            __builtin_amdgcn_sched_barrier(0); }
         if (j == 16) { const int tq = r32 >> 3;
 #pragma unroll
             for (int r = 0; r < 16; ++r) { const int kl = (r & 3) + 8 * (r >> 2) + 4 * hh; if (!(kl < 4 && kl <= tq)) s0[r] = -1e30f; s1[r] = -1e30f; } }
@@ -1217,10 +1296,10 @@
         if (IN(P + 1) && (PHM & 4)) for (int rep = 0; rep < REPS(4); ++rep) { if (rep) xcd_barrier(bar);
             unsigned* ctr = ctl + CW_Q + 64 * (2 * l + 8 * rep); const int um = rep ? (UM2) : (UM);
             for (;;) { int u = q_next(ctr, slot, tid);
+                if (u < 64) { if (um & 4) ssd_sample_unit(l, u, lds, tid); continue; } u -= 64;
+                if (u < 128) { if (um & 8) gdn_sample_unit(l, u, lds, tid); continue; } u -= 128;
                 if (u < 256) { if (um & 1) { ssd_s1_unit(l, u, lds, tid); if (UDUP & 1) { __syncthreads(); ssd_s1_unit(l, u, lds, tid); } } continue; } u -= 256;
                 if (u < 1024) { if (um & 2) { gdn_prep_unit(l, u, lds, tid); if (UDUP & 2) { __syncthreads(); gdn_prep_unit(l, u, lds, tid); } } continue; } u -= 1024;
-                if (u < 64) { if (um & 4) ssd_sample_unit(l, u, lds, tid); continue; } u -= 64;
-                if (u < 128) { if (um & 8) gdn_sample_unit(l, u, lds, tid); continue; } u -= 128;
                 if (u < 516) { if (um & 16) e1_unit(l, u, tid); continue; }
                 break; }
         }
```
